# Kernel tuning notes

Hardware: AMD Instinct MI355X
Metric: run time of the kernel (lower is better)

The kernel has to match this reference:

```python
"""One layer of a hybrid autoregressive decoder trunk (Hymba-style parallel head groups).

Inputs:
  x          (BATCH, SEQ, D_MODEL) float32  residual stream
  p          (DEPTH, BATCH, SEQ, 256) float32 per-layer input embeddings
  positions  (BATCH, SEQ) int32 absolute token positions (used by rotary)
  plus all learned parameters (leading DEPTH axis).
Output: (BATCH, SEQ, D_MODEL).

Per layer (DeepNorm post-norm):
  h   = x @ W_in  -> [q | k | v | conv_a | conv_gate]
  att = sliding-window GQA (window 128, per-head sinks, partial rotary) on q,k,v
  cnv = Conformer conv group: GLU -> causal depthwise conv(31) -> LayerNorm -> swish
  x   = LN1(alpha * x + concat(att, cnv) @ W_out)
  r   = alpha * x + PEER(x)
  x   = LN2(r + sigmoid(r @ W_gate) * (p[i] @ W_ple))
"""
import jax, jax.numpy as jnp
from jax import lax

D_MODEL = 1024
BATCH = 16
SEQ = 2048
DEPTH = 1

N_Q_HEADS = 8
N_KV_HEADS = 2
HEAD_DIM = 64
ATTN_WIDTH = N_Q_HEADS * HEAD_DIM
KV_WIDTH = N_KV_HEADS * HEAD_DIM
WINDOW = 128
BLOCK = 128
ROPE_THETA = 500000.0
ROPE_DIM = HEAD_DIM // 4
CONV_WIDTH = D_MODEL - ATTN_WIDTH
CONV_WIDTH_K = 31
MIX_WIDTH = ATTN_WIDTH + CONV_WIDTH
IN_WIDTH = ATTN_WIDTH + 2 * KV_WIDTH + 2 * CONV_WIDTH
PEER_HEADS = 8
N_KEYS = 128
N_EXPERTS = N_KEYS * N_KEYS
PEER_QUERY_DIM = 256
PEER_HALF = PEER_QUERY_DIM // 2
PEER_TOPK = 16
PEER_CHUNK = 128
PLE_DIM = 256
DEEPNORM_ALPHA = (2 * DEPTH) ** 0.25
DEEPNORM_BETA = (8 * DEPTH) ** -0.25
LN_EPS = 1e-5
NEG_INF = -1e30


def layer_norm(x, g, b):
    xf = x.astype(jnp.float32)
    mu = jnp.mean(xf, axis=-1, keepdims=True)
    var = jnp.mean(jnp.square(xf - mu), axis=-1, keepdims=True)
    y = (xf - mu) * lax.rsqrt(var + LN_EPS) * g.astype(jnp.float32) + b.astype(jnp.float32)
    return y.astype(x.dtype)


def partial_rotary(t, positions):
    half = ROPE_DIM // 2
    inv_freq = ROPE_THETA ** (-jnp.arange(half, dtype=jnp.float32) * (2.0 / ROPE_DIM))
    ang = positions.astype(jnp.float32)[..., None] * inv_freq
    cos = jnp.cos(ang)[:, :, None, :]
    sin = jnp.sin(ang)[:, :, None, :]
    tr = t[..., :ROPE_DIM].astype(jnp.float32)
    t1, t2 = tr[..., :half], tr[..., half:]
    rot = jnp.concatenate([t1 * cos - t2 * sin, t2 * cos + t1 * sin], axis=-1).astype(t.dtype)
    return jnp.concatenate([rot, t[..., ROPE_DIM:]], axis=-1)


def sliding_window_attention(q, k, v, sinks):
    b, s = q.shape[0], q.shape[1]
    nb = s // BLOCK
    g = N_Q_HEADS // N_KV_HEADS
    qb = q.reshape(b, nb, BLOCK, N_KV_HEADS, g, HEAD_DIM)

    def band(t):
        tp = jnp.pad(t, ((0, 0), (BLOCK, 0), (0, 0), (0, 0)))
        tp = tp.reshape(b, nb + 1, BLOCK, N_KV_HEADS, HEAD_DIM)
        return jnp.concatenate([tp[:, :-1], tp[:, 1:]], axis=2)

    kb, vb = band(k), band(v)
    scores = jnp.einsum('bnqkgd,bnskd->bnkgqs', qb, kb).astype(jnp.float32) * (HEAD_DIM ** -0.5)
    qi = jnp.arange(BLOCK)[:, None]
    si = jnp.arange(2 * BLOCK)[None, :]
    diff = qi + BLOCK - si
    blk = jnp.arange(nb)[:, None, None]
    valid = (diff >= 0) & (diff < WINDOW) & (blk * BLOCK - BLOCK + si[None] >= 0)
    scores = jnp.where(valid[None, :, None, None], scores, NEG_INF)
    sink = sinks.astype(jnp.float32).reshape(1, 1, N_KV_HEADS, g, 1, 1)
    m = jnp.maximum(jnp.max(scores, axis=-1, keepdims=True), sink)
    e = jnp.exp(scores - m)
    denom = jnp.sum(e, axis=-1, keepdims=True) + jnp.exp(sink - m)
    probs = (e / denom).astype(v.dtype)
    out = jnp.einsum('bnkgqs,bnskd->bnqkgd', probs, vb)
    return out.reshape(b, s, ATTN_WIDTH)


def conv_group(a, gate, conv_w, conv_b, ln_g, ln_b):
    h = a * jax.nn.sigmoid(gate)
    h = lax.conv_general_dilated(
        h, conv_w[:, None, :].astype(h.dtype), window_strides=(1,),
        padding=((CONV_WIDTH_K - 1, 0),),
        dimension_numbers=('NWC', 'WIO', 'NWC'),
        feature_group_count=CONV_WIDTH) + conv_b
    h = layer_norm(h, ln_g, ln_b)
    return jax.nn.silu(h)


def peer(x, w_query, sub_keys, u_table, v_table):
    b, s, d = x.shape
    t = b * s
    xt = x.reshape(t, d)
    q = (xt @ w_query).reshape(t, PEER_HEADS, 2, PEER_HALF)
    sc = jnp.einsum('thpc,hpnc->thpn', q, sub_keys).astype(jnp.float32)
    top_s, top_i = lax.top_k(sc, PEER_TOPK)
    cand = top_s[:, :, 0, :, None] + top_s[:, :, 1, None, :]
    best_s, best_c = lax.top_k(cand.reshape(t, PEER_HEADS, PEER_TOPK * PEER_TOPK), PEER_TOPK)
    i1 = jnp.take_along_axis(top_i[:, :, 0], best_c // PEER_TOPK, axis=-1)
    i2 = jnp.take_along_axis(top_i[:, :, 1], best_c % PEER_TOPK, axis=-1)
    n_chunks = t // PEER_CHUNK
    ids = (i1 * N_KEYS + i2).reshape(n_chunks, PEER_CHUNK, PEER_HEADS * PEER_TOPK)
    gates = jax.nn.softmax(best_s, axis=-1).astype(x.dtype).reshape(n_chunks, PEER_CHUNK, PEER_HEADS * PEER_TOPK)
    xc = xt.reshape(n_chunks, PEER_CHUNK, d)

    def chunk(args):
        xk, idk, gk = args
        u = jnp.take(u_table, idk, axis=0)
        h = jnp.einsum('cd,ced->ce', xk, u)
        act = jax.nn.gelu(h, approximate=False) * gk
        return jnp.einsum('ce,ced->cd', act, jnp.take(v_table, idk, axis=0))

    out = lax.map(chunk, (xc, ids, gates))
    return out.reshape(b, s, d)


def setup_inputs(seed: int = 0) -> dict:
    key = jax.random.key(seed)
    ks = jax.random.split(key, 24)
    f32 = jnp.float32
    nrm = lambda k, shape, scale: jax.random.normal(k, shape, f32) * scale
    x = jax.random.normal(ks[0], (BATCH, SEQ, D_MODEL), f32)
    p = jax.random.normal(ks[1], (DEPTH, BATCH, SEQ, PLE_DIM), f32)
    offsets = jax.random.randint(ks[2], (BATCH,), 0, 1024, dtype=jnp.int32)
    positions = (offsets[:, None] + jnp.arange(SEQ, dtype=jnp.int32)[None, :]).astype(jnp.int32)
    return {
        "x": x,
        "p": p,
        "positions": positions,
        "w_in": nrm(ks[3], (DEPTH, D_MODEL, IN_WIDTH), D_MODEL ** -0.5),
        "sinks": nrm(ks[4], (DEPTH, N_Q_HEADS), 0.5),
        "conv_w": nrm(ks[5], (DEPTH, CONV_WIDTH_K, CONV_WIDTH), CONV_WIDTH_K ** -0.5),
        "conv_b": nrm(ks[6], (DEPTH, CONV_WIDTH), 0.01),
        "conv_ln_g": 1.0 + nrm(ks[7], (DEPTH, CONV_WIDTH), 0.02),
        "conv_ln_b": nrm(ks[8], (DEPTH, CONV_WIDTH), 0.01),
        "w_out": nrm(ks[9], (DEPTH, MIX_WIDTH, D_MODEL), DEEPNORM_BETA * MIX_WIDTH ** -0.5),
        "ln1_g": 1.0 + nrm(ks[10], (DEPTH, D_MODEL), 0.02),
        "ln1_b": nrm(ks[11], (DEPTH, D_MODEL), 0.01),
        "peer_query": nrm(ks[12], (DEPTH, D_MODEL, PEER_HEADS * PEER_QUERY_DIM), D_MODEL ** -0.5),
        "peer_keys": nrm(ks[13], (DEPTH, PEER_HEADS, 2, N_KEYS, PEER_HALF), PEER_HALF ** -0.5),
        "peer_u": nrm(ks[14], (DEPTH, N_EXPERTS, D_MODEL), D_MODEL ** -0.5),
        "peer_v": nrm(ks[15], (DEPTH, N_EXPERTS, D_MODEL), DEEPNORM_BETA * PEER_HEADS ** -0.5),
        "ple_proj": nrm(ks[16], (DEPTH, PLE_DIM, D_MODEL), DEEPNORM_BETA * PLE_DIM ** -0.5),
        "ple_gate": nrm(ks[17], (DEPTH, D_MODEL, D_MODEL), D_MODEL ** -0.5),
        "ln2_g": 1.0 + nrm(ks[18], (DEPTH, D_MODEL), 0.02),
        "ln2_b": nrm(ks[19], (DEPTH, D_MODEL), 0.01),
    }


def reference(x, p, positions, w_in, sinks, conv_w, conv_b, conv_ln_g, conv_ln_b, w_out,
              ln1_g, ln1_b, peer_query, peer_keys, peer_u, peer_v, ple_proj, ple_gate,
              ln2_g, ln2_b):
    b, s, _ = x.shape
    splits = [ATTN_WIDTH, ATTN_WIDTH + KV_WIDTH, ATTN_WIDTH + 2 * KV_WIDTH,
              ATTN_WIDTH + 2 * KV_WIDTH + CONV_WIDTH]
    for i in range(DEPTH):
        h = x @ w_in[i]
        q, k, v, ca, cg = jnp.split(h, splits, axis=-1)
        q = partial_rotary(q.reshape(b, s, N_Q_HEADS, HEAD_DIM), positions)
        k = partial_rotary(k.reshape(b, s, N_KV_HEADS, HEAD_DIM), positions)
        v = v.reshape(b, s, N_KV_HEADS, HEAD_DIM)
        attn = sliding_window_attention(q, k, v, sinks[i])
        conv = conv_group(ca, cg, conv_w[i], conv_b[i], conv_ln_g[i], conv_ln_b[i])
        mixed = jnp.concatenate([attn, conv], axis=-1) @ w_out[i]
        x = layer_norm(DEEPNORM_ALPHA * x + mixed, ln1_g[i], ln1_b[i])
        r = DEEPNORM_ALPHA * x + peer(x, peer_query[i], peer_keys[i], peer_u[i], peer_v[i])
        e = jax.nn.sigmoid(r @ ple_gate[i]) * (p[i] @ ple_proj[i])
        x = layer_norm(r + e, ln2_g[i], ln2_b[i])
    return x
```

## Files before the change

kernel.hip:

```cpp
#include <hip/hip_runtime.h>
#include <stdint.h>
#include <cstdio>

typedef unsigned short bf16_t;
typedef short bf16x8 __attribute__((ext_vector_type(8)));
typedef float f32x4 __attribute__((ext_vector_type(4)));
typedef unsigned u32x4 __attribute__((ext_vector_type(4)));
typedef float f32x2 __attribute__((ext_vector_type(2)));
typedef long i64;

#define T_TOK 32768
#define SEQ 2048
#define DM 1024
#define INW 1792
#define ALPHA 1.189207115002721f
#define LN_EPS 1e-5f

__device__ __forceinline__ bf16_t f2bf(float f) {
    unsigned u = __float_as_uint(f);
    u += 0x7fffu + ((u >> 16) & 1u);
    return (bf16_t)(u >> 16);
}
__device__ __forceinline__ float bf2f(bf16_t b) { return __uint_as_float(((unsigned)b) << 16); }
__device__ __forceinline__ float bflo(unsigned w) { return __uint_as_float(w << 16); }
__device__ __forceinline__ float bfhi(unsigned w) { return __uint_as_float(w & 0xffff0000u); }
__device__ __forceinline__ unsigned pack2(float a, float b) { return (unsigned)f2bf(a) | ((unsigned)f2bf(b) << 16); }

__device__ __forceinline__ float sigmul(float x, float g) { return x * __builtin_amdgcn_rcpf(1.0f + __expf(-g)); }
__device__ __forceinline__ float wave_sum(float v) {
#pragma unroll
    for (int o = 32; o >= 1; o >>= 1) v += __shfl_xor(v, o);
    return v;
}

struct Params {
    const float *x, *p; const int* pos;
    const float *w_in, *sinks, *conv_w, *conv_b, *cln_g, *cln_b, *w_out, *ln1_g, *ln1_b;
    const float *wq, *keys, *pu, *pv, *ple_proj, *ple_gate, *ln2_g, *ln2_b;
    float* out;
    bf16_t *xb, *pb, *WinT, *WoutT, *WgT, *WpT, *keysb, *Wqb, *MT, *hb, *mixb, *rb;
    float *y1, *gates, *rope, *stats, *wgb;
    bf16_t *y1b, *yext, *mext; unsigned* cb2;
    bf16_t* sc2;
    bf16_t* hp;
    int *ids;
    unsigned char *u8, *v8;
    unsigned* bar;
};

__device__ void cvt_rows(const float* __restrict__ src, bf16_t* __restrict__ dst, size_t n) {
    const size_t nv = n / 8, gs = (size_t)gridDim.x * blockDim.x;
    for (size_t i = (size_t)blockIdx.x * blockDim.x + threadIdx.x; i < nv; i += 4 * gs) {
        f32x4 a[4], b[4];
#pragma unroll
        for (int q = 0; q < 4; ++q) { const size_t k = (i + q * gs < nv) ? i + q * gs : i; a[q] = ((const f32x4*)src)[2 * k]; b[q] = ((const f32x4*)src)[2 * k + 1]; }
#pragma unroll
        for (int q = 0; q < 4; ++q) {
            if (i + q * gs < nv) {
                u32x4 o; o[0] = pack2(a[q][0], a[q][1]); o[1] = pack2(a[q][2], a[q][3]); o[2] = pack2(b[q][0], b[q][1]); o[3] = pack2(b[q][2], b[q][3]);
                ((u32x4*)dst)[i + q * gs] = o;
            }
        }
    }
}
__device__ __forceinline__ int win_row(int n) {
    if (n < 768) return n;
    const int isg = n >= 1280 ? 1 : 0, c = n - (isg ? 1280 : 768);
    const int tt = c >> 6, wc = (c >> 5) & 1, k2 = (c >> 4) & 1, rest = c & 15;
    return 768 + 128 * tt + wc * 64 + (k2 * 2 + isg) * 16 + rest;
}
template <bool WIN = false>
__device__ void transpose_cvt(const float* __restrict__ W, bf16_t* __restrict__ Wt, int K, int N, float* tile  ) {
    const int tk = K / 64, tn = N / 64;
    const int tid = threadIdx.x;
    for (int t = blockIdx.x; t < tk * tn; t += gridDim.x) {
        const int k0 = (t / tn) * 64, n0 = (t % tn) * 64;
        f32x4 v[4];
#pragma unroll
        for (int i = 0; i < 4; ++i) v[i] = *(const f32x4*)(W + (size_t)(k0 + (tid >> 4) + 16 * i) * N + n0 + (tid & 15) * 4);
        __syncthreads();
#pragma unroll
        for (int i = 0; i < 4; ++i)
#pragma unroll
            for (int j = 0; j < 4; ++j) tile[((tid >> 4) + 16 * i) * 65 + (tid & 15) * 4 + j] = v[i][j];
        __syncthreads();
        const int n = tid >> 2, kc = (tid & 3) * 16;
        u32x4 o0, o1;
#pragma unroll
        for (int q = 0; q < 4; ++q) {
            o0[q] = pack2(tile[(kc + 2 * q) * 65 + n], tile[(kc + 2 * q + 1) * 65 + n]);
            o1[q] = pack2(tile[(kc + 8 + 2 * q) * 65 + n], tile[(kc + 8 + 2 * q + 1) * 65 + n]);
        }
        const int nd = WIN ? win_row(n0 + n) : n0 + n;
        *(u32x4*)(Wt + (size_t)nd * K + k0 + kc) = o0;
        *(u32x4*)(Wt + (size_t)nd * K + k0 + kc + 8) = o1;
    }
}
__device__ void cvt_wq_fold(const Params& p, unsigned char* smem) {
    for (int i = blockIdx.x * 256 + threadIdx.x; i < DM * 256; i += gridDim.x * 256) {
        const int d = i >> 8, c8 = (i & 255) * 8;
        const float gd = p.ln1_g[d];
        const f32x4 a = *(const f32x4*)(p.wq + (size_t)d * 2048 + c8), b = *(const f32x4*)(p.wq + (size_t)d * 2048 + c8 + 4);
        u32x4 o; o[0] = pack2(a[0] * gd, a[1] * gd); o[1] = pack2(a[2] * gd, a[3] * gd); o[2] = pack2(b[0] * gd, b[1] * gd); o[3] = pack2(b[2] * gd, b[3] * gd);
        *(u32x4*)(p.Wqb + (size_t)d * 2048 + c8) = o;
    }
    float* red = (float*)smem;
    const int lane = threadIdx.x & 63, wid = threadIdx.x >> 6;
    for (int cb = blockIdx.x; cb < 512; cb += gridDim.x) {
        f32x4 sg = {0.f, 0.f, 0.f, 0.f}, sb = {0.f, 0.f, 0.f, 0.f};
#pragma unroll
        for (int q = 0; q < 4; ++q) {
            const int d = threadIdx.x * 4 + q;
            const f32x4 v = *(const f32x4*)(p.wq + (size_t)d * 2048 + cb * 4);
            sg += v * p.ln1_g[d]; sb += v * p.ln1_b[d];
        }
        __syncthreads();
#pragma unroll
        for (int q = 0; q < 4; ++q) {
            const float a = wave_sum(sg[q]), b = wave_sum(sb[q]);
            if (lane == 0) { red[wid * 8 + q] = a; red[wid * 8 + 4 + q] = b; }
        }
        __syncthreads();
        if (threadIdx.x < 8) {
            const float t = (red[threadIdx.x] + red[8 + threadIdx.x]) + (red[16 + threadIdx.x] + red[24 + threadIdx.x]);
            p.wgb[(threadIdx.x >> 2) * 2048 + cb * 4 + (threadIdx.x & 3)] = t;
        }
    }
}
template <bool FOLD>
__device__ void cvt_table_fp8(const Params& p, const float* __restrict__ src, unsigned char* __restrict__ dst, bf16_t* __restrict__ scl, int rows) {
    const int lane = threadIdx.x & 63, wid = threadIdx.x >> 6;
    const int nw = gridDim.x * 4;
    for (int r0 = blockIdx.x * 4 + wid; r0 < rows; r0 += 4 * nw) {
        f32x4 v[4][4];
#pragma unroll
        for (int q = 0; q < 4; ++q) {
            const int r = (r0 + q * nw < rows) ? r0 + q * nw : r0;
            const float* sr = src + (size_t)r * DM + lane * 16;
#pragma unroll
            for (int k = 0; k < 4; ++k) v[q][k] = *(const f32x4*)(sr + 4 * k);
        }
        f32x4 gv[4], bv[4];
        if (FOLD) {
#pragma unroll
            for (int k = 0; k < 4; ++k) { gv[k] = *(const f32x4*)(p.ln1_g + lane * 16 + 4 * k); bv[k] = *(const f32x4*)(p.ln1_b + lane * 16 + 4 * k); }
        }
#pragma unroll
        for (int q = 0; q < 4; ++q) {
            const int r = r0 + q * nw;
            if (FOLD) {
                float cu = 0.f, bu = 0.f;
#pragma unroll
                for (int k = 0; k < 4; ++k) { bu += (bv[k][0] * v[q][k][0] + bv[k][1] * v[q][k][1]) + (bv[k][2] * v[q][k][2] + bv[k][3] * v[q][k][3]); v[q][k] = v[q][k] * gv[k]; cu += (v[q][k][0] + v[q][k][1]) + (v[q][k][2] + v[q][k][3]); }
                cu = wave_sum(cu); bu = wave_sum(bu);
                if (lane == 0 && r < rows) p.cb2[r] = pack2(cu, bu);
            }
            float m = 0.f;
#pragma unroll
            for (int k = 0; k < 4; ++k)
#pragma unroll
                for (int i = 0; i < 4; ++i) m = fmaxf(m, fabsf(v[q][k][i]));
#pragma unroll
            for (int o = 32; o >= 1; o >>= 1) m = fmaxf(m, __shfl_xor(m, o));
            int ex = (m > 0.f) ? (8 - (int)((__float_as_uint(m) >> 23) & 0xffu) + 127 - ((__float_as_uint(m) & 0x7fffffu) > 0x600000u ? 1 : 0)) : 0;
            ex = min(max(ex, -100), 100);
            const float sc = __uint_as_float((unsigned)(127 + ex) << 23);
            u32x4 w;
#pragma unroll
            for (int k = 0; k < 4; ++k)
                w[k] = __builtin_amdgcn_cvt_pk_fp8_f32(v[q][k][2] * sc, v[q][k][3] * sc, __builtin_amdgcn_cvt_pk_fp8_f32(v[q][k][0] * sc, v[q][k][1] * sc, 0, false), true);
            if (r < rows) {
                *(u32x4*)(dst + (size_t)(lane >> 3) * (16384 * 128) + (size_t)r * 128 + (lane & 7) * 16) = w;
                if (lane == 0) scl[2 * r] = (bf16_t)(((unsigned)(127 - ex) << 23) >> 16);
            }
        }
    }
}
__device__ void ph_prep(const Params& p, unsigned char* smem) {
    float* tile = (float*)smem;
    cvt_rows(p.x, p.xb, (size_t)T_TOK * DM);
    cvt_rows(p.p, p.pb, (size_t)T_TOK * 256);
    cvt_table_fp8<true>(p, p.pu, p.u8, p.sc2, 16384);
    cvt_table_fp8<false>(p, p.pv, p.v8, p.sc2 + 1, 16384);
    cvt_rows(p.keys, p.keysb, (size_t)16 * 128 * 128);
    for (int i = blockIdx.x * 256 + threadIdx.x; i < T_TOK * 8; i += gridDim.x * 256) {
        const int t = i >> 3, j = i & 7;
        const float inv = powf(500000.0f, -(float)j * 0.125f);
        float sn, cs; sincosf((float)p.pos[t] * inv, &sn, &cs);
        p.rope[t * 16 + j] = cs; p.rope[t * 16 + 8 + j] = sn;
    }
    transpose_cvt<true>(p.w_in, p.WinT, DM, INW, tile);
    transpose_cvt(p.w_out, p.WoutT, DM, DM, tile);
    cvt_wq_fold(p, smem);
    transpose_cvt(p.ple_gate, p.WgT, DM, DM, tile);
    transpose_cvt(p.ple_proj, p.WpT, 256, DM, tile);
}

#define LDS_AS __attribute__((address_space(3)))
#define GEMM_STAGE 32768
template <bool PRE = false, bool NEXT = false>
__device__ __forceinline__ void gemm128(const bf16_t* __restrict__ A, int lda, const bf16_t* __restrict__ Bt, int ldb, int K,
                                        unsigned char* smem, f32x4 (&acc)[4][4],
                                        const bf16_t* __restrict__ nA = nullptr, int nlda = 0, const bf16_t* __restrict__ nB = nullptr, int nldb = 0) {
    LDS_AS unsigned char* lds = (LDS_AS unsigned char*)smem;
    const int tid = threadIdx.x, lane = tid & 63, wid = __builtin_amdgcn_readfirstlane(tid >> 6);
    const int wr = wid >> 1, wc = wid & 1, fr = lane & 15, fq = lane >> 4;
    const int nk = K / 64;
    const int prow = lane >> 3, pc = (lane & 7) ^ prow;
    const bf16_t* gA = A + (size_t)(wid * 32 + prow) * lda + pc * 8;
    const bf16_t* gB = Bt + (size_t)(wid * 32 + prow) * ldb + pc * 8;
    const size_t a8 = (size_t)8 * lda, b8 = (size_t)8 * ldb;
#define GEMM_ISSUE(kt, st) do { \
        _Pragma("unroll") for (int _i = 0; _i < 4; ++_i) { \
            __builtin_amdgcn_global_load_lds((const unsigned*)(gA + _i * a8 + (size_t)(kt) * 64), (LDS_AS unsigned*)(lds + (st) * GEMM_STAGE + (wid * 4 + _i) * 1024), 16, 0, 0); \
            __builtin_amdgcn_global_load_lds((const unsigned*)(gB + _i * b8 + (size_t)(kt) * 64), (LDS_AS unsigned*)(lds + (st) * GEMM_STAGE + 16384 + (wid * 4 + _i) * 1024), 16, 0, 0); \
        } } while (0)
    const int swz0 = ((0 * 4 + fq) ^ (fr & 7)) * 16, swz1 = ((1 * 4 + fq) ^ (fr & 7)) * 16;
    const int aoff = (wr * 64 + fr) * 128, boff = 16384 + (wc * 64 + fr) * 128;
    if (!PRE) GEMM_ISSUE(0, 0);
#pragma unroll 1
    for (int kt = 0; kt < nk; ++kt) {
        const int st = kt & 1;
        asm volatile("s_waitcnt vmcnt(0)" ::: "memory");
        __builtin_amdgcn_s_barrier();
        asm volatile("" ::: "memory");
        if (kt + 1 < nk) GEMM_ISSUE(kt + 1, st ^ 1);
        else if (NEXT) {
            const bf16_t* qA = nA + (size_t)(wid * 32 + prow) * nlda + pc * 8;
            const bf16_t* qB = nB + (size_t)(wid * 32 + prow) * nldb + pc * 8;
#pragma unroll
            for (int _i = 0; _i < 4; ++_i) {
                __builtin_amdgcn_global_load_lds((const unsigned*)(qA + (size_t)(_i * 8) * nlda), (LDS_AS unsigned*)(lds + (wid * 4 + _i) * 1024), 16, 0, 0);
                __builtin_amdgcn_global_load_lds((const unsigned*)(qB + (size_t)(_i * 8) * nldb), (LDS_AS unsigned*)(lds + 16384 + (wid * 4 + _i) * 1024), 16, 0, 0);
            }
        }
        const LDS_AS unsigned char* sb = lds + st * GEMM_STAGE;
        bf16x8 af0[4], bf0[4], af1[4], bf1[4];
#pragma unroll
        for (int mi = 0; mi < 4; ++mi) af0[mi] = *(const LDS_AS bf16x8*)(sb + aoff + mi * 2048 + swz0);
#pragma unroll
        for (int ni = 0; ni < 4; ++ni) bf0[ni] = *(const LDS_AS bf16x8*)(sb + boff + ni * 2048 + swz0);
#pragma unroll
        for (int mi = 0; mi < 4; ++mi) af1[mi] = *(const LDS_AS bf16x8*)(sb + aoff + mi * 2048 + swz1);
#pragma unroll
        for (int ni = 0; ni < 4; ++ni) bf1[ni] = *(const LDS_AS bf16x8*)(sb + boff + ni * 2048 + swz1);
#pragma unroll
        for (int mi = 0; mi < 4; ++mi)
#pragma unroll
            for (int ni = 0; ni < 4; ++ni)
                acc[mi][ni] = __builtin_amdgcn_mfma_f32_16x16x32_bf16(bf0[ni], af0[mi], acc[mi][ni], 0, 0, 0);
#pragma unroll
        for (int mi = 0; mi < 4; ++mi)
#pragma unroll
            for (int ni = 0; ni < 4; ++ni)
                acc[mi][ni] = __builtin_amdgcn_mfma_f32_16x16x32_bf16(bf1[ni], af1[mi], acc[mi][ni], 0, 0, 0);
        __builtin_amdgcn_sched_group_barrier(0x100, 8, 0);
#pragma unroll
        for (int q = 0; q < 8; ++q) { __builtin_amdgcn_sched_group_barrier(0x008, 2, 0); __builtin_amdgcn_sched_group_barrier(0x100, 1, 0); }
        __builtin_amdgcn_sched_group_barrier(0x008, 16, 0);
        asm volatile("s_waitcnt lgkmcnt(0)" ::: "memory");
        __builtin_amdgcn_s_barrier();
        asm volatile("" ::: "memory");
    }
#undef GEMM_ISSUE
}
#define GW_STAGE 24576
__device__ __forceinline__ void gemmW(const bf16_t* __restrict__ A, int lda, const bf16_t* __restrict__ Bt, int ldb, int K,
                                      unsigned char* smem, f32x4 (&acc)[4][8]) {
    LDS_AS unsigned char* lds = (LDS_AS unsigned char*)smem;
    const int tid = threadIdx.x, lane = tid & 63, wid = __builtin_amdgcn_readfirstlane(tid >> 6);
    const int wr = wid >> 1, wc = wid & 1, fr = lane & 15, fq = lane >> 4;
    const int nk = K / 32;
    const int prow = lane >> 2, pc = (lane & 3) ^ ((4 - ((prow >> 2) & 3)) & 3);
    const bf16_t* gA = A + (size_t)(wid * 32 + prow) * lda + pc * 8;
    const bf16_t* gB = Bt + (size_t)(wid * 64 + prow) * ldb + pc * 8;
    const size_t a16 = (size_t)16 * lda, b16 = (size_t)16 * ldb;
#define GW_ISSUE(kt, st) do { \
        _Pragma("unroll") for (int _i = 0; _i < 2; ++_i) \
            __builtin_amdgcn_global_load_lds((const unsigned*)(gA + _i * a16 + (size_t)(kt) * 32), (LDS_AS unsigned*)(lds + (st) * GW_STAGE + (wid * 2 + _i) * 1024), 16, 0, 0); \
        _Pragma("unroll") for (int _i = 0; _i < 4; ++_i) \
            __builtin_amdgcn_global_load_lds((const unsigned*)(gB + _i * b16 + (size_t)(kt) * 32), (LDS_AS unsigned*)(lds + (st) * GW_STAGE + 8192 + (wid * 4 + _i) * 1024), 16, 0, 0); \
        } while (0)
    const int swz = (fq ^ ((4 - ((fr >> 2) & 3)) & 3)) * 16;
    const int aoff = (wr * 64 + fr) * 64 + swz, boff = 8192 + (wc * 128 + fr) * 64 + swz;
    GW_ISSUE(0, 0);
#pragma unroll 1
    for (int kt = 0; kt < nk; ++kt) {
        const int st = kt & 1;
        asm volatile("s_waitcnt vmcnt(0)" ::: "memory");
        __builtin_amdgcn_s_barrier();
        asm volatile("" ::: "memory");
        if (kt + 1 < nk) GW_ISSUE(kt + 1, st ^ 1);
        const LDS_AS unsigned char* sb = lds + st * GW_STAGE;
        bf16x8 af[4], bfr[8];
#pragma unroll
        for (int mi = 0; mi < 4; ++mi) af[mi] = *(const LDS_AS bf16x8*)(sb + aoff + mi * 1024);
#pragma unroll
        for (int ni = 0; ni < 8; ++ni) bfr[ni] = *(const LDS_AS bf16x8*)(sb + boff + ni * 1024);
#pragma unroll
        for (int ni = 0; ni < 8; ++ni)
#pragma unroll
            for (int mi = 0; mi < 4; ++mi)
                acc[mi][ni] = __builtin_amdgcn_mfma_f32_16x16x32_bf16(bfr[ni], af[mi], acc[mi][ni], 0, 0, 0);
        asm volatile("s_waitcnt lgkmcnt(0)" ::: "memory");
        __builtin_amdgcn_s_barrier();
        asm volatile("" ::: "memory");
    }
#undef GW_ISSUE
}
__device__ __forceinline__ void zero_accw(f32x4 (&acc)[4][8]) {
#pragma unroll
    for (int a = 0; a < 4; ++a)
#pragma unroll
        for (int b = 0; b < 8; ++b) acc[a][b] = (f32x4){0.f, 0.f, 0.f, 0.f};
}
__device__ __forceinline__ void zero_acc(f32x4 (&acc)[4][4]) {
#pragma unroll
    for (int a = 0; a < 4; ++a)
#pragma unroll
        for (int b = 0; b < 4; ++b) acc[a][b] = (f32x4){0.f, 0.f, 0.f, 0.f};
}
#define GEMM_SMEM (2 * GEMM_STAGE)

__device__ void ph_gemm_in(const Params& p, unsigned char* smem, const int vb) {
    const int ntn = INW / 128;
    const int tid = threadIdx.x, lane = tid & 63, wid = tid >> 6, wr = wid >> 1, wc = wid & 1, fr = lane & 15, fq = lane >> 4;
    const int ntiles = (T_TOK / 128) * ntn;
    bool pre = false;
    for (int t = vb; t < ntiles; t += gridDim.x) {
        const int m0 = (t / ntn) * 128, n0 = (t % ntn) * 128;
        const int tn = t + gridDim.x;
        const bool has_next = tn < ntiles;
        const bf16_t* nA = p.xb + (size_t)((has_next ? tn : t) / ntn) * 128 * DM;
        const bf16_t* nB = p.WinT + (size_t)((has_next ? tn : t) % ntn) * 128 * DM;
        f32x4 acc[4][4]; zero_acc(acc);
        if (pre) { if (has_next) gemm128<true, true>(p.xb + (size_t)m0 * DM, DM, p.WinT + (size_t)n0 * DM, DM, DM, smem, acc, nA, DM, nB, DM);
                   else          gemm128<true, false>(p.xb + (size_t)m0 * DM, DM, p.WinT + (size_t)n0 * DM, DM, DM, smem, acc); }
        else     { if (has_next) gemm128<false, true>(p.xb + (size_t)m0 * DM, DM, p.WinT + (size_t)n0 * DM, DM, DM, smem, acc, nA, DM, nB, DM);
                   else          gemm128<false, false>(p.xb + (size_t)m0 * DM, DM, p.WinT + (size_t)n0 * DM, DM, DM, smem, acc); }
        pre = has_next;
        if (n0 >= 768) {
            const int cb = ((n0 - 768) >> 7) * 64 + wc * 32 + fq * 4;
#pragma unroll
            for (int mi = 0; mi < 4; ++mi) {
                const int row = m0 + wr * 64 + mi * 16 + fr;
#pragma unroll
                for (int k2 = 0; k2 < 2; ++k2) {
                    const f32x4 a = acc[mi][2 * k2], gt = acc[mi][2 * k2 + 1];
                    uint2 o; o.x = pack2(sigmul(a[0], gt[0]), sigmul(a[1], gt[1])); o.y = pack2(sigmul(a[2], gt[2]), sigmul(a[3], gt[3]));
                    *(uint2*)(p.hb + (size_t)row * INW + 768 + cb + k2 * 16) = o;
                }
            }
        } else {
#pragma unroll
        for (int mi = 0; mi < 4; ++mi) {
            const int row = m0 + wr * 64 + mi * 16 + fr;
#pragma unroll
            for (int ni = 0; ni < 4; ++ni) {
                const int col0 = n0 + wc * 64 + ni * 16;
                f32x4 v = acc[mi][ni];
                if (col0 < 640 && (col0 & 63) == 0) {
                    const f32x4 cs = *(const f32x4*)(p.rope + (size_t)row * 16 + (fq & 1) * 4), sn = *(const f32x4*)(p.rope + (size_t)row * 16 + 8 + (fq & 1) * 4);
#pragma unroll
                    for (int r = 0; r < 4; ++r) {
                        const float other = __shfl_xor(v[r], 32);
                        v[r] = (fq < 2) ? (v[r] * cs[r] - other * sn[r]) : (v[r] * cs[r] + other * sn[r]);
                    }
                }
                uint2 o; o.x = pack2(v[0], v[1]); o.y = pack2(v[2], v[3]);
                *(uint2*)(p.hb + (size_t)row * INW + col0 + fq * 4) = o;
            }
        }
        }
    }
}

#define ASTR 72
#define VSTR 260
typedef float f32x16 __attribute__((ext_vector_type(16)));
typedef unsigned u32x2 __attribute__((ext_vector_type(2)));
__device__ void ph_attn(const Params& p, unsigned char* smem, const int vb) {
    bf16_t* sK = (bf16_t*)smem;
    bf16_t* sVt = sK + 256 * ASTR;
    const int tid = threadIdx.x, lane = tid & 63, wid = tid >> 6, r32 = lane & 31, hh = lane >> 5;
    const float C1 = 0.125f * 1.4426950408889634f, LOG2E = 1.4426950408889634f;
    for (int u = vb; u < 16 * 16 * 2; u += gridDim.x) {
        const int kvh = u & 1, nb = (u >> 1) & 15, b = u >> 5;
        __syncthreads();
        for (int c = tid; c < 256 * 8; c += 256) {
            const int li = c >> 3, kc = c & 7;
            const int pos = nb * 128 - 128 + li;
            u32x4 kv = {0u, 0u, 0u, 0u}, vv = {0u, 0u, 0u, 0u};
            if (pos >= 0) {
                const bf16_t* base = p.hb + (size_t)(b * SEQ + pos) * INW;
                kv = *(const u32x4*)(base + 512 + kvh * 64 + kc * 8);
                vv = *(const u32x4*)(base + 640 + kvh * 64 + kc * 8);
            }
            *(u32x4*)(sK + li * ASTR + kc * 8) = kv;
#pragma unroll
            for (int i = 0; i < 4; ++i) {
                sVt[(kc * 8 + 2 * i) * VSTR + li] = (bf16_t)(vv[i] & 0xffffu);
                sVt[(kc * 8 + 2 * i + 1) * VSTR + li] = (bf16_t)(vv[i] >> 16);
            }
        }
        __syncthreads();
        const int hq = kvh * 4 + wid;
        const float sink2 = p.sinks[hq] * LOG2E;
        bf16x8 qn[4];
        {
            const size_t tr0 = (size_t)(b * SEQ + nb * 128 + r32);
#pragma unroll
            for (int ks = 0; ks < 4; ++ks) qn[ks] = *(const bf16x8*)(p.hb + tr0 * INW + hq * 64 + ks * 16 + hh * 8);
        }
#pragma unroll 1
        for (int qt = 0; qt < 4; ++qt) {
            const size_t trow = (size_t)(b * SEQ + nb * 128 + qt * 32 + r32);
            bf16x8 qf[4];
#pragma unroll
            for (int ks = 0; ks < 4; ++ks) qf[ks] = qn[ks];
            {
                const size_t trn = (size_t)(b * SEQ + nb * 128 + (qt < 3 ? qt + 1 : qt) * 32 + r32);
#pragma unroll
                for (int ks = 0; ks < 4; ++ks) qn[ks] = *(const bf16x8*)(p.hb + trn * INW + hq * 64 + ks * 16 + hh * 8);
            }
            f32x16 S[5];
#pragma unroll
            for (int j = 0; j < 5; ++j) {
#pragma unroll
                for (int r = 0; r < 16; ++r) S[j][r] = 0.f;
#pragma unroll
                for (int ks = 0; ks < 4; ++ks) {
                    const bf16x8 a = *(const bf16x8*)(sK + ((qt + j) * 32 + r32) * ASTR + ks * 16 + hh * 8);
                    S[j] = __builtin_amdgcn_mfma_f32_32x32x16_bf16(a, qf[ks], S[j], 0, 0, 0);
                }
            }
            float m2 = sink2;
#pragma unroll
            for (int j = 0; j < 5; ++j) {
                const bool tile_ok = (nb > 0) || (qt + j >= 4);
#pragma unroll
                for (int r = 0; r < 16; ++r) {
                    const int kl = (r & 3) + 8 * (r >> 2) + 4 * hh;
                    bool ok = tile_ok;
                    if (j == 0) ok = ok && (kl > r32);
                    if (j == 4) ok = ok && (kl <= r32);
                    const float t = ok ? S[j][r] * C1 : -1.0e30f;
                    S[j][r] = t;
                    m2 = fmaxf(m2, t);
                }
            }
            m2 = fmaxf(m2, __shfl_xor(m2, 32));
            float l = 0.f;
#pragma unroll
            for (int j = 0; j < 5; ++j)
#pragma unroll
                for (int r = 0; r < 16; ++r) { const float e = __builtin_amdgcn_exp2f(S[j][r] - m2); S[j][r] = e; l += e; }
            l += __shfl_xor(l, 32);
            l += __builtin_amdgcn_exp2f(sink2 - m2);
            f32x16 O[2];
#pragma unroll
            for (int dt = 0; dt < 2; ++dt)
#pragma unroll
                for (int r = 0; r < 16; ++r) O[dt][r] = 0.f;
#pragma unroll
            for (int j = 0; j < 5; ++j)
#pragma unroll
                for (int s2 = 0; s2 < 2; ++s2) {
                    u32x4 pw;
#pragma unroll
                    for (int k = 0; k < 4; ++k) pw[k] = pack2(S[j][8 * s2 + 2 * k], S[j][8 * s2 + 2 * k + 1]);
                    const bf16x8 pf = __builtin_bit_cast(bf16x8, pw);
                    const int kbase = (qt + j) * 32 + 16 * s2 + 4 * hh;
#pragma unroll
                    for (int dt = 0; dt < 2; ++dt) {
                        const bf16_t* vp = sVt + (dt * 32 + r32) * VSTR + kbase;
                        const u32x2 v0 = *(const u32x2*)(vp), v1 = *(const u32x2*)(vp + 8);
                        const u32x4 vw = {v0[0], v0[1], v1[0], v1[1]};
                        O[dt] = __builtin_amdgcn_mfma_f32_32x32x16_bf16(__builtin_bit_cast(bf16x8, vw), pf, O[dt], 0, 0, 0);
                    }
                }
            const float il = __builtin_amdgcn_rcpf(l);
#pragma unroll
            for (int dt = 0; dt < 2; ++dt)
#pragma unroll
                for (int g = 0; g < 4; ++g) {
                    u32x2 w;
                    w[0] = pack2(O[dt][4 * g] * il, O[dt][4 * g + 1] * il);
                    w[1] = pack2(O[dt][4 * g + 2] * il, O[dt][4 * g + 3] * il);
                    *(u32x2*)(p.mixb + trow * DM + hq * 64 + dt * 32 + 8 * g + 4 * hh) = w;
                }
        }
    }
}

#define CV_ROWS 62
__device__ void ph_conv(const Params& p, unsigned char* smem, const int vb) {
    bf16_t* gl = (bf16_t*)smem;
    float* red = (float*)(smem + CV_ROWS * 1024);
    const int tid = threadIdx.x, lane = tid & 63, wid = tid >> 6;
    const f32x2 lg = *(const f32x2*)(p.cln_g + 2 * tid), lb = *(const f32x2*)(p.cln_b + 2 * tid);
    for (int u = vb; u < T_TOK / 32; u += gridDim.x) {
        const int tok0 = u * 32, s0 = tok0 & (SEQ - 1);
        __syncthreads();
#pragma unroll 1
        for (int bt = 0; bt < 2; ++bt) {
            u32x4 av[8];
#pragma unroll
            for (int it = 0; it < 8; ++it) {
                const int ch = tid + (bt * 8 + it) * 256, row = min(ch >> 6, CV_ROWS - 1), k = ch & 63;
                const int rr = (s0 - 30 + row >= 0) ? row : 30;
                av[it] = *(const u32x4*)(p.hb + (size_t)(tok0 - 30 + rr) * INW + 768 + k * 8);
            }
#pragma unroll
            for (int it = 0; it < 8; ++it) {
                const int ch = tid + (bt * 8 + it) * 256, row = ch >> 6, k = ch & 63;
                const bool ok = (s0 - 30 + row >= 0);
                const u32x4 o = ok ? av[it] : (u32x4){0u, 0u, 0u, 0u};
                if (row < CV_ROWS) *(u32x4*)(gl + row * 512 + k * 8) = o;
            }
        }
        __syncthreads();
        float w0[31], w1[31];
#pragma unroll
        for (int k = 0; k < 31; ++k) { const f32x2 wv = *(const f32x2*)(p.conv_w + k * 512 + 2 * tid); w0[k] = wv.x; w1[k] = wv.y; }
        const f32x2 bias = *(const f32x2*)(p.conv_b + 2 * tid);
#pragma unroll 1
        for (int jh = 0; jh < 2; ++jh) {
            float a0[16], a1[16];
#pragma unroll
            for (int jl = 0; jl < 16; ++jl) { a0[jl] = bias.x; a1[jl] = bias.y; }
            const bf16_t* gp = gl + (jh * 16) * 512 + 2 * tid;
#pragma unroll
            for (int il = 0; il < 46; ++il) {
                const unsigned gw = *(const unsigned*)(gp + il * 512);
                const float g0 = bflo(gw), g1 = bfhi(gw);
#pragma unroll
                for (int jl = 0; jl < 16; ++jl)
                    if (il - jl >= 0 && il - jl <= 30) { a0[jl] += w0[il - jl] * g0; a1[jl] += w1[il - jl] * g1; }
                if ((il & 3) == 3) __builtin_amdgcn_sched_barrier(0);
            }
            float v[32];
#pragma unroll
            for (int jl = 0; jl < 16; ++jl) { v[jl] = a0[jl] + a1[jl]; v[16 + jl] = a0[jl] * a0[jl] + a1[jl] * a1[jl]; }
#pragma unroll
            for (int st = 16; st >= 1; st >>= 1) {
                const bool up = (lane & st) != 0;
#pragma unroll
                for (int i2 = 0; i2 < st; ++i2) {
                    const float keep = up ? v[i2 + st] : v[i2], send = up ? v[i2] : v[i2 + st];
                    v[i2] = keep + __shfl_xor(send, st);
                }
            }
            const float tot = v[0] + __shfl_xor(v[0], 32);
            __syncthreads();
            if (lane < 32) red[wid * 32 + lane] = tot;
            __syncthreads();
#pragma unroll
            for (int jl = 0; jl < 16; ++jl) {
                const float sm = (red[jl] + red[32 + jl]) + (red[64 + jl] + red[96 + jl]);
                const float sq = (red[16 + jl] + red[48 + jl]) + (red[80 + jl] + red[112 + jl]);
                const float mu = sm * (1.0f / 512.0f);
                const float rstd = rsqrtf(fmaxf(sq * (1.0f / 512.0f) - mu * mu, 0.f) + LN_EPS);
                const float y0 = (a0[jl] - mu) * rstd * lg.x + lb.x, y1 = (a1[jl] - mu) * rstd * lg.y + lb.y;
                *(unsigned*)(p.mixb + (size_t)(tok0 + jh * 16 + jl) * DM + 512 + 2 * tid) = pack2(sigmul(y0, y0), sigmul(y1, y1));
            }
        }
    }
}

__device__ void ph_gemm_out(const Params& p, unsigned char* smem, const int vb) {
    const int ntn = DM / 256;
    const int tid = threadIdx.x, lane = tid & 63, wid = tid >> 6, wr = wid >> 1, wc = wid & 1, fr = lane & 15, fq = lane >> 4;
    for (int t = vb; t < (T_TOK / 128) * ntn; t += gridDim.x) {
        const int m0 = (t / ntn) * 128, n0 = (t % ntn) * 256;
        f32x4 acc[4][8]; zero_accw(acc);
        u32x2 xq[2][8];
#define GO_XLD(mi, buf) do { const int _row = m0 + wr * 64 + (mi) * 16 + fr; \
            _Pragma("unroll") for (int _ni = 0; _ni < 8; ++_ni) xq[buf][_ni] = *(const u32x2*)(p.xb + (size_t)_row * DM + n0 + wc * 128 + _ni * 16 + fq * 4); } while (0)
        gemmW(p.mixb + (size_t)m0 * DM, DM, p.WoutT + (size_t)n0 * DM, DM, DM, smem, acc);
        GO_XLD(0, 0);
#pragma unroll
        for (int mi = 0; mi < 4; ++mi) {
            const int row = m0 + wr * 64 + mi * 16 + fr;
            if (mi < 3) GO_XLD(mi + 1, (mi + 1) & 1);
            float sm = 0.f, sq = 0.f;
#pragma unroll
            for (int ni = 0; ni < 8; ++ni) {
                const int col = n0 + wc * 128 + ni * 16 + fq * 4;
                const u32x2 xw = xq[mi & 1][ni];
                const f32x4 xv = {bflo(xw[0]), bfhi(xw[0]), bflo(xw[1]), bfhi(xw[1])};
                const f32x4 y = xv * ALPHA + acc[mi][ni];
                sm += (y[0] + y[1]) + (y[2] + y[3]); sq += (y[0] * y[0] + y[1] * y[1]) + (y[2] * y[2] + y[3] * y[3]);
                u32x2 o; o[0] = pack2(y[0], y[1]); o[1] = pack2(y[2], y[3]);
                *(u32x2*)(p.y1b + (size_t)row * DM + col) = o;
            }
            sm += __shfl_xor(sm, 16); sq += __shfl_xor(sq, 16); sm += __shfl_xor(sm, 32); sq += __shfl_xor(sq, 32);
            if (fq == 0) *(f32x2*)(p.stats + (size_t)row * 16 + ((n0 >> 8) * 2 + wc) * 2) = (f32x2){sm, sq};
        }
    }
}

__device__ __forceinline__ void ln_row(const float* __restrict__ src, const float* __restrict__ g, const float* __restrict__ bta,
                                       float* __restrict__ dstf, bf16_t* __restrict__ dstb, int lane) {
    f32x4 v[4]; float s = 0.f;
#pragma unroll
    for (int i = 0; i < 4; ++i) { v[i] = *(const f32x4*)(src + i * 256 + lane * 4); s += (v[i][0] + v[i][1]) + (v[i][2] + v[i][3]); }
    const float mu = wave_sum(s) * (1.0f / 1024.0f);
    float q = 0.f;
#pragma unroll
    for (int i = 0; i < 4; ++i) { const f32x4 d = v[i] - mu; q += (d[0] * d[0] + d[1] * d[1]) + (d[2] * d[2] + d[3] * d[3]); }
    const float rstd = rsqrtf(wave_sum(q) * (1.0f / 1024.0f) + LN_EPS);
#pragma unroll
    for (int i = 0; i < 4; ++i) {
        const f32x4 gg = *(const f32x4*)(g + i * 256 + lane * 4), bb = *(const f32x4*)(bta + i * 256 + lane * 4);
        const f32x4 y = (v[i] - mu) * rstd * gg + bb;
        if (dstf) *(f32x4*)(dstf + i * 256 + lane * 4) = y;
        if (dstb) { uint2 o; o.x = pack2(y[0], y[1]); o.y = pack2(y[2], y[3]); *(uint2*)(dstb + i * 256 + lane * 4) = o; }
    }
}
__device__ void ph_ln2(const Params& p, const int vb) {
    const int lane = threadIdx.x & 63, wid = threadIdx.x >> 6;
    for (int r = vb * 4 + wid; r < T_TOK; r += gridDim.x * 4)
        ln_row(p.out + (size_t)r * DM, p.ln2_g, p.ln2_b, p.out + (size_t)r * DM, (bf16_t*)nullptr, lane);
}

#define QSTR 136
__device__ __forceinline__ int f2key(float f) { const int b = __float_as_int(f); return b ^ ((b >> 31) & 0x7fffffff); }
__device__ __forceinline__ float key2f(int k) { return __int_as_float(k ^ ((k >> 31) & 0x7fffffff)); }
__device__ __forceinline__ void sort16_desc(int (&a)[16]) {
#pragma unroll
    for (int lk = 1; lk <= 4; ++lk) {
#pragma unroll
        for (int lj = lk - 1; lj >= 0; --lj) {
            const int k = 1 << lk, j = 1 << lj;
#pragma unroll
            for (int i = 0; i < 16; ++i) {
                const int l = i ^ j;
                if (l > i) {
                    const int hi = max(a[i], a[l]), lo = min(a[i], a[l]);
                    if ((i & k) == 0) { a[i] = hi; a[l] = lo; } else { a[i] = lo; a[l] = hi; }
                }
            }
        }
    }
}
__device__ __forceinline__ void merge_top16(int (&a)[16], const int (&b)[16]) {
#pragma unroll
    for (int i = 0; i < 16; ++i) a[i] = max(a[i], b[15 - i]);
#pragma unroll
    for (int lj = 3; lj >= 0; --lj) {
        const int j = 1 << lj;
#pragma unroll
        for (int i = 0; i < 16; ++i) {
            const int l = i ^ j;
            if (l > i) { const int hi = max(a[i], a[l]), lo = min(a[i], a[l]); a[i] = hi; a[l] = lo; }
        }
    }
}
__device__ __forceinline__ void top16_of_64(int (&v)[4][16]) {
    sort16_desc(v[0]); sort16_desc(v[1]); sort16_desc(v[2]); sort16_desc(v[3]);
    merge_top16(v[0], v[1]); merge_top16(v[0], v[2]); merge_top16(v[0], v[3]);
}

__device__ void ph_mprep(const Params& p, unsigned char* smem, const int vb) {
    if (vb < 8) {
        const int n = vb * 256 + threadIdx.x, hp = n >> 7;
        const float* kr = p.keys + (size_t)n * 128;
        float a = 0.f, b = 0.f;
        for (int c4 = 0; c4 < 128; c4 += 4) {
            const f32x4 kv = *(const f32x4*)(kr + c4), wg = *(const f32x4*)(p.wgb + hp * 128 + c4), wb = *(const f32x4*)(p.wgb + 2048 + hp * 128 + c4);
            a += (kv[0] * wg[0] + kv[1] * wg[1]) + (kv[2] * wg[2] + kv[3] * wg[3]);
            b += (kv[0] * wb[0] + kv[1] * wb[1]) + (kv[2] * wb[2] + kv[3] * wb[3]);
        }
        u32x4 c0 = {pack2(a, b), 0u, 0u, 0u}; const u32x4 z4 = {0u, 0u, 0u, 0u};
        u32x4* me = (u32x4*)(p.mext + (size_t)n * 32);
        me[0] = c0; me[1] = z4; me[2] = z4; me[3] = z4;
    }
    const int tid = threadIdx.x, lane = tid & 63, wid = tid >> 6, wr = wid >> 1, wc = wid & 1, fr = lane & 15, fq = lane >> 4;
    for (int t = vb; t < 16 * 8; t += gridDim.x) {
        const int hp = t >> 3, d0 = (t & 7) * 128;
        f32x4 acc[4][4]; zero_acc(acc);
        gemm128(p.keysb + (size_t)hp * 128 * 128, 128, p.Wqb + (size_t)d0 * 2048 + hp * 128, 2048, 128, smem, acc);
#pragma unroll
        for (int mi = 0; mi < 4; ++mi)
#pragma unroll
            for (int ni = 0; ni < 4; ++ni) {
                uint2 o; o.x = pack2(acc[mi][ni][0], acc[mi][ni][1]); o.y = pack2(acc[mi][ni][2], acc[mi][ni][3]);
                *(uint2*)(p.MT + (size_t)(hp * 128 + wr * 64 + mi * 16 + fr) * DM + d0 + wc * 64 + ni * 16 + fq * 4) = o;
            }
    }
}

__device__ __forceinline__ void route_topk(const f32x16 (&S)[8], int pp, int hh, int (&K)[16]) {
    int v[4][16];
#pragma unroll
    for (int mt = 0; mt < 4; ++mt)
#pragma unroll
        for (int r = 0; r < 16; ++r) {
            const int n = mt * 32 + (r & 3) + 8 * (r >> 2) + 4 * hh;
            v[mt][r] = (f2key(S[pp * 4 + mt][r]) & ~0x7F) | (127 - n);
        }
    top16_of_64(v);
    int o[16];
#pragma unroll
    for (int i = 0; i < 16; ++i) o[i] = __shfl_xor(v[0][i], 32);
    merge_top16(v[0], o);
#pragma unroll
    for (int i = 0; i < 16; ++i) K[i] = v[0][i];
}
#define RT_STEPS 33
template <bool PRE, bool NEXT>
__device__ __forceinline__ void route_gemm(const Params& p, unsigned char* smem, int m0, int h, f32x16 (&S)[8], int nm0, int nh, int& sp) {
    LDS_AS unsigned char* lds = (LDS_AS unsigned char*)smem;
    const int tid = threadIdx.x, lane = tid & 63, wid = __builtin_amdgcn_readfirstlane(tid >> 6);
    const int r32 = lane & 31, hh = lane >> 5;
    const int prow = lane >> 2, pc = (lane & 3) ^ ((4 - ((prow >> 2) & 3)) & 3);
    const bf16_t* gA = p.y1b + (size_t)(m0 + wid * 32 + prow) * DM + pc * 8;
    const bf16_t* gB = p.MT + (size_t)(h * 256 + wid * 64 + prow) * DM + pc * 8;
    const bf16_t* eA = p.yext + (size_t)(m0 + wid * 32 + prow) * 32 + pc * 8;
    const bf16_t* eB = p.mext + (size_t)(h * 256 + wid * 64 + prow) * 32 + pc * 8;
    const size_t r16 = (size_t)16 * DM;
#define RH_ISSUE_AT(pa, sa, pb, sb_, st) do { \
        _Pragma("unroll") for (int _i = 0; _i < 2; ++_i) \
            __builtin_amdgcn_global_load_lds((const unsigned*)((pa) + _i * (sa)), (LDS_AS unsigned*)(lds + (st) * GW_STAGE + (wid * 2 + _i) * 1024), 16, 0, 0); \
        _Pragma("unroll") for (int _i = 0; _i < 4; ++_i) \
            __builtin_amdgcn_global_load_lds((const unsigned*)((pb) + _i * (sb_)), (LDS_AS unsigned*)(lds + (st) * GW_STAGE + 8192 + (wid * 4 + _i) * 1024), 16, 0, 0); \
        } while (0)
#pragma unroll
    for (int mt = 0; mt < 8; ++mt)
#pragma unroll
        for (int r = 0; r < 16; ++r) S[mt][r] = 0.f;
    const int fx = (4 - ((r32 >> 2) & 3)) & 3;
    const int toff = (wid * 32 + r32) * 64, koff = 8192 + r32 * 64;
    if (!PRE) RH_ISSUE_AT(gA, r16, gB, r16, sp);
#pragma unroll 1
    for (int kt = 0; kt < RT_STEPS; ++kt) {
        const int st = (kt + sp) & 1;
        asm volatile("s_waitcnt vmcnt(0)" ::: "memory");
        __builtin_amdgcn_s_barrier();
        asm volatile("" ::: "memory");
        if (kt + 1 < RT_STEPS - 1) RH_ISSUE_AT(gA + (size_t)(kt + 1) * 32, r16, gB + (size_t)(kt + 1) * 32, r16, st ^ 1);
        else if (kt + 1 == RT_STEPS - 1) RH_ISSUE_AT(eA, (size_t)(16 * 32), eB, (size_t)(16 * 32), st ^ 1);
        else if (NEXT) {
            const bf16_t* qA = p.y1b + (size_t)(nm0 + wid * 32 + prow) * DM + pc * 8;
            const bf16_t* qB = p.MT + (size_t)(nh * 256 + wid * 64 + prow) * DM + pc * 8;
            RH_ISSUE_AT(qA, r16, qB, r16, st ^ 1);
        }
        const LDS_AS unsigned char* sb = lds + st * GW_STAGE;
#pragma unroll
        for (int k16 = 0; k16 < 2; ++k16) {
            const int sw = ((k16 * 2 + hh) ^ fx) * 16;
            const bf16x8 b = *(const LDS_AS bf16x8*)(sb + toff + sw);
#pragma unroll
            for (int mt = 0; mt < 8; ++mt) {
                const bf16x8 a = *(const LDS_AS bf16x8*)(sb + koff + mt * 2048 + sw);
                S[mt] = __builtin_amdgcn_mfma_f32_32x32x16_bf16(a, b, S[mt], 0, 0, 0);
            }
        }
        asm volatile("s_waitcnt lgkmcnt(0)" ::: "memory");
        __builtin_amdgcn_s_barrier();
        asm volatile("" ::: "memory");
    }
    sp ^= (RT_STEPS & 1);
#undef RH_ISSUE_AT
}

__device__ void ph_route(const Params& p, unsigned char* smem, const int vb) {
    const int tid = threadIdx.x, lane = tid & 63, wid = tid >> 6;
    const int r32 = lane & 31, hh = lane >> 5;
    const int hmask = -hh;
    int* KL = (int*)(smem + 2 * GW_STAGE + (size_t)wid * 32 * 33 * 4);
    const int nunits = (T_TOK / 128) * 8;
    bool pre = false; int sp = 0;
    for (int u = vb; u < nunits; u += gridDim.x) {
        const int m0 = (u >> 3) * 128, h = u & 7;
        const int un = u + gridDim.x;
        const bool has_next = un < nunits;
        const int nm0 = ((has_next ? un : u) >> 3) * 128, nh = (has_next ? un : u) & 7;
        float mu, rstd;
        {
            const float* stp = p.stats + (size_t)(m0 + wid * 32 + r32) * 16;
            const f32x4 a = *(const f32x4*)(stp), b = *(const f32x4*)(stp + 4), c4 = *(const f32x4*)(stp + 8), d = *(const f32x4*)(stp + 12);
            const float sm = (a[0] + a[2]) + (b[0] + b[2]) + (c4[0] + c4[2]) + (d[0] + d[2]);
            const float sq = (a[1] + a[3]) + (b[1] + b[3]) + (c4[1] + c4[3]) + (d[1] + d[3]);
            mu = sm * (1.0f / 1024.0f);
            rstd = rsqrtf(fmaxf(sq * (1.0f / 1024.0f) - mu * mu, 0.f) + LN_EPS);
        }
        {
            bf16_t* ye = p.yext + (size_t)(m0 + wid * 32 + r32) * 32 + hh * 16;
            const u32x4 z4 = {0u, 0u, 0u, 0u};
            u32x4 c0 = z4; if (hh == 0) c0[0] = pack2(-mu, __builtin_amdgcn_rcpf(rstd));
            *(u32x4*)(ye) = c0; *(u32x4*)(ye + 8) = z4;
        }
        f32x16 S[8];
        if (pre) { if (has_next) route_gemm<true, true>(p, smem, m0, h, S, nm0, nh, sp); else route_gemm<true, false>(p, smem, m0, h, S, nm0, nh, sp); }
        else     { if (has_next) route_gemm<false, true>(p, smem, m0, h, S, nm0, nh, sp); else route_gemm<false, false>(p, smem, m0, h, S, nm0, nh, sp); }
        int K0[16], K1[16];
        route_topk(S, 0, hh, K0);
        route_topk(S, 1, hh, K1);
        pre = has_next;
#pragma unroll
        for (int i = 0; i < 16; ++i) KL[r32 * 33 + hh * 16 + i] = K0[i] ^ ((K0[i] ^ K1[i]) & hmask);
        float s1[16], s2[16];
#pragma unroll
        for (int i = 0; i < 16; ++i) { s1[i] = key2f(K0[i] & ~0x7F); s2[i] = key2f(K1[i] & ~0x7F); }
        int c[4][16];
#pragma unroll
        for (int i = 0; i < 16; ++i)
#pragma unroll
            for (int j = 0; j < 16; ++j)
                if ((i + 1) * (j + 1) <= 16) {
                    constexpr int OFFS[16] = {0, 16, 24, 29, 33, 36, 38, 40, 42, 43, 44, 45, 46, 47, 48, 49};
                    const int q = OFFS[i] + j;
                    c[q >> 4][q & 15] = (f2key(s1[i] + s2[j]) & ~0xFF) | (255 - (i * 16 + j));
                }
#pragma unroll
        for (int qq = 50; qq < 64; ++qq) c[qq >> 4][qq & 15] = (int)0x80000000;
        top16_of_64(c);
        const float mx = key2f(c[0][0] & ~0xFF);
        float e[16]; float den = 0.f;
#pragma unroll
        for (int i = 0; i < 16; ++i) { e[i] = __expf(rstd * (key2f(c[0][i] & ~0xFF) - mx)); den += e[i]; }
        const float inv = __builtin_amdgcn_rcpf(den);
        const size_t ob = (size_t)(m0 + wid * 32 + r32) * 128 + h * 16 + hh * 8;
        int idv[8]; float gv[8];
#pragma unroll
        for (int qq = 0; qq < 8; ++qq) {
            const int F = c[0][qq] ^ ((c[0][qq] ^ c[0][8 + qq]) & hmask);
            gv[qq] = __int_as_float(__float_as_int(e[qq]) ^ ((__float_as_int(e[qq]) ^ __float_as_int(e[8 + qq])) & hmask)) * inv;
            const int idx = 255 - (F & 0xFF);
            const int k0 = KL[r32 * 33 + (idx >> 4)], k1 = KL[r32 * 33 + 16 + (idx & 15)];
            idv[qq] = (127 - (k0 & 0x7F)) * 128 + (127 - (k1 & 0x7F));
        }
        *(int4*)(p.ids + ob) = make_int4(idv[0], idv[1], idv[2], idv[3]);
        *(int4*)(p.ids + ob + 4) = make_int4(idv[4], idv[5], idv[6], idv[7]);
        *(float4*)(p.gates + ob) = make_float4(gv[0], gv[1], gv[2], gv[3]);
        *(float4*)(p.gates + ob + 4) = make_float4(gv[4], gv[5], gv[6], gv[7]);
    }
}

__device__ __forceinline__ float gelu_gate(float h, float g) { return 0.5f * h * (1.0f + erff(h * 0.70710678118654752f)) * g; }

__device__ void ph_peer_u(const Params& p, unsigned char* smem, const int vb) {
    const int lane = threadIdx.x & 63, wid = __builtin_amdgcn_readfirstlane(threadIdx.x >> 6);
    const int q = lane >> 3, c = lane & 7, j = lane & 15, kb = lane >> 4;
    const int nlb = gridDim.x >> 3, s = vb / nlb, lb = vb - s * nlb;
    const int stride = nlb * 4, t0 = lb * 4 + wid;
    const int ntok = (T_TOK - t0 + stride - 1) / stride;
    if (ntok <= 0) return;
    LDS_AS unsigned char* wb = (LDS_AS unsigned char*)smem + wid * 18432;
    LDS_AS unsigned char* ring = wb + 16384;
    const unsigned char* ubase = p.u8 + (size_t)s * (16384 * 128) + ((c ^ q) * 16);
    const unsigned char* ubase1 = p.u8 + (size_t)s * (16384 * 128) + ((c ^ q ^ 1) * 16);
    const unsigned char* rsrc; unsigned rstr;
    if (lane < 32) { rsrc = (const unsigned char*)p.ids + lane * 16; rstr = 512; }
    else if (lane < 48) { rsrc = (const unsigned char*)p.y1b + s * 256 + (lane - 32) * 16; rstr = 2048; }
    else { rsrc = (const unsigned char*)p.stats + ((2 * s + 1) >> 2) * 16; rstr = 64; }
#define PM_TOK(n) (t0 + ((n) < ntok ? (n) : ntok - 1) * stride)
#define PM_RING(n) do { if (lane < 49) __builtin_amdgcn_global_load_lds((const unsigned*)(rsrc + (size_t)PM_TOK(n) * rstr), (LDS_AS unsigned*)(ring + ((n) & 1) * 1024), 16, 0, 0); } while (0)
#define PM_IDS(n, ia, ib) do { const LDS_AS u32x4* _q = (const LDS_AS u32x4*)(ring + ((n) & 1) * 1024 + q * 32); \
        const u32x4 _a0 = _q[0], _a1 = _q[1], _b0 = _q[16], _b1 = _q[17]; \
        ia[0] = _a0[0]; ia[1] = _a0[1]; ia[2] = _a0[2]; ia[3] = _a0[3]; ia[4] = _a1[0]; ia[5] = _a1[1]; ia[6] = _a1[2]; ia[7] = _a1[3]; \
        ib[0] = _b0[0]; ib[1] = _b0[1]; ib[2] = _b0[2]; ib[3] = _b0[3]; ib[4] = _b1[0]; ib[5] = _b1[1]; ib[6] = _b1[2]; ib[7] = _b1[3]; } while (0)
#define PM_DMA(i, id) __builtin_amdgcn_global_load_lds((const unsigned*)((((i) & 1) ? ubase1 : ubase) + (size_t)(id) * 128), (LDS_AS unsigned*)(wb + (i) * 1024), 16, 0, 0)
    const int key = (j & 7) ^ (j >> 3);
    const LDS_AS unsigned char* brd = wb + j * 128 + (((2 * kb) ^ key) * 16);
    const int bx1 = (key & 1) ? -16 : 16;
    const LDS_AS unsigned char* ard = ring + (j & 1) * 1024 + 832 + kb * 32;
    PM_RING(0); PM_RING(1);
    asm volatile("s_waitcnt vmcnt(0)" ::: "memory");
    {
        unsigned ia[8], ib[8]; PM_IDS(0, ia, ib);
#pragma unroll
        for (int m = 0; m < 4; ++m) { PM_DMA(2 * m, ia[m]); PM_DMA(2 * m + 1, ib[m]); }
#pragma unroll
        for (int m = 4; m < 8; ++m) { PM_DMA(2 * m, ia[m]); PM_DMA(2 * m + 1, ib[m]); }
    }
    const int sqi = ((2 * s + 1) & 3) * 4;
#define PM_XLOAD(nn, xw, ssq) do { const LDS_AS unsigned char* _sl = ring + ((nn) & 1) * 1024; \
        xw = *(const LDS_AS unsigned*)(_sl + 512 + lane * 4); ssq = *(const LDS_AS float*)(_sl + 768 + sqi); } while (0)
#define PM_XCONV(xw, ssq, xq0, xq1, iscv) do { \
        const int _e2 = (int)(__float_as_uint(ssq) >> 23) - 126;              \
        int _eh = (_e2 + 1) >> 1; _eh = _eh < -60 ? -60 : (_eh > 60 ? 60 : _eh);    \
        const float _sc = __uint_as_float((unsigned)(127 + 8 - _eh) << 23); iscv = __uint_as_float((unsigned)(127 - 8 + _eh) << 23); \
        const float _x0 = bflo(xw) * _sc, _x1 = bfhi(xw) * _sc; \
        const unsigned _h8 = (unsigned)__builtin_amdgcn_cvt_pk_fp8_f32(_x0, _x1, 0, false); \
        const f32x2 _hd = __builtin_amdgcn_cvt_pk_f32_fp8((int)_h8, false); \
        const unsigned _l8 = (unsigned)__builtin_amdgcn_cvt_pk_fp8_f32(_x0 - _hd.x, _x1 - _hd.y, 0, false); \
        *(LDS_AS unsigned short*)(ring + 832 + lane * 2) = (unsigned short)_h8; \
        *(LDS_AS unsigned short*)(ring + 1024 + 832 + lane * 2) = (unsigned short)_l8; \
        xq0 = *(const LDS_AS u32x4*)(ard); xq1 = *(const LDS_AS u32x4*)(ard + 16); } while (0)
    u32x4 xc0, xc1; float isc;
    { unsigned xw; float ssq; PM_XLOAD(0, xw, ssq); PM_XCONV(xw, ssq, xc0, xc1, isc); }
#pragma unroll 1
    for (int n = 0; n < ntok; ++n) {
        const int t = t0 + n * stride;
        i64 xa[4];
        xa[0] = (i64)(((unsigned long long)xc0[1] << 32) | xc0[0]); xa[1] = (i64)(((unsigned long long)xc0[3] << 32) | xc0[2]);
        xa[2] = (i64)(((unsigned long long)xc1[1] << 32) | xc1[0]); xa[3] = (i64)(((unsigned long long)xc1[3] << 32) | xc1[2]);
        const float isc_cur = isc;
        f32x4 acc[8];
        asm volatile("s_waitcnt vmcnt(16)" ::: "memory");
        unsigned ia[8], ib[8]; PM_IDS(n + 1, ia, ib);
        asm volatile("s_waitcnt lgkmcnt(0)" ::: "memory");
        PM_RING(n + 2);
        u32x4 bq[2][2]; unsigned xwn; float ssqn; u32x4 xn0, xn1; float iscn;
        asm volatile("s_waitcnt vmcnt(15)" ::: "memory");
        bq[0][0] = *(const LDS_AS u32x4*)(brd); bq[0][1] = *(const LDS_AS u32x4*)(brd + bx1);
#pragma unroll
        for (int m = 0; m < 8; ++m) {
            if (m < 7) {
                asm volatile("s_waitcnt vmcnt(13)" ::: "memory");
                bq[(m + 1) & 1][0] = *(const LDS_AS u32x4*)(brd + (m + 1) * 2048); bq[(m + 1) & 1][1] = *(const LDS_AS u32x4*)(brd + (m + 1) * 2048 + bx1);
                asm volatile("s_waitcnt lgkmcnt(2)" ::: "memory");
            } else {
                asm volatile("s_waitcnt lgkmcnt(0)" ::: "memory");
            }
            PM_DMA(2 * m, ia[m]); PM_DMA(2 * m + 1, ib[m]);
            const u32x4 b0 = bq[m & 1][0], b1 = bq[m & 1][1];
            f32x4 a = {0.f, 0.f, 0.f, 0.f};
            a = __builtin_amdgcn_mfma_f32_16x16x32_fp8_fp8(xa[0], (i64)(((unsigned long long)b0[1] << 32) | b0[0]), a, 0, 0, 0);
            a = __builtin_amdgcn_mfma_f32_16x16x32_fp8_fp8(xa[1], (i64)(((unsigned long long)b0[3] << 32) | b0[2]), a, 0, 0, 0);
            a = __builtin_amdgcn_mfma_f32_16x16x32_fp8_fp8(xa[2], (i64)(((unsigned long long)b1[1] << 32) | b1[0]), a, 0, 0, 0);
            a = __builtin_amdgcn_mfma_f32_16x16x32_fp8_fp8(xa[3], (i64)(((unsigned long long)b1[3] << 32) | b1[2]), a, 0, 0, 0);
            acc[m] = a;
            if (m == 1) PM_XLOAD(n + 1, xwn, ssqn);
            if (m == 4) PM_XCONV(xwn, ssqn, xn0, xn1, iscn);
        }
        if (lane < 16) {
            u32x4 o;
#pragma unroll
            for (int k = 0; k < 4; ++k) o[k] = pack2((acc[2 * k][0] + acc[2 * k][1]) * isc_cur, (acc[2 * k + 1][0] + acc[2 * k + 1][1]) * isc_cur);
            *(u32x4*)(p.hp + ((size_t)t * 8 + s) * 128 + lane * 8) = o;
        }
        xc0 = xn0; xc1 = xn1; isc = iscn;
    }
    asm volatile("s_waitcnt vmcnt(0)" ::: "memory");
}
__device__ void ph_peer_act(const Params& p, unsigned char* smem, const int vb) {
    const int lane = threadIdx.x & 63, wid = threadIdx.x >> 6;
    unsigned* lsc = (unsigned*)smem;
    LDS_AS unsigned char* img = (LDS_AS unsigned char*)smem + 65536 + wid * 256;
    __syncthreads();
    for (int i = threadIdx.x; i < 16384 / 4; i += 256) *(u32x4*)(lsc + 4 * i) = *(const u32x4*)((const unsigned*)p.sc2 + 4 * i);
    __syncthreads();
    const int e0 = 2 * lane, e1 = e0 + 1;
    const int ix0 = (e0 & 3) * 32 + ((e0 >> 2) & 3) * 8 + (e0 >> 4), ix1 = (e1 & 3) * 32 + ((e1 >> 2) & 3) * 8 + (e1 >> 4);
    for (int t = vb * 4 + wid; t < T_TOK; t += gridDim.x * 4) {
        f32x2 h = {0.f, 0.f};
#pragma unroll
        for (int s = 0; s < 8; ++s) { const unsigned w = *(const unsigned*)(p.hp + ((size_t)t * 8 + s) * 128 + 2 * lane); h += (f32x2){bflo(w), bfhi(w)}; }
        f32x2 pq = *(const f32x2*)(p.stats + (size_t)t * 16 + (lane & 7) * 2);
        pq.x += __shfl_xor(pq.x, 1); pq.y += __shfl_xor(pq.y, 1); pq.x += __shfl_xor(pq.x, 2); pq.y += __shfl_xor(pq.y, 2); pq.x += __shfl_xor(pq.x, 4); pq.y += __shfl_xor(pq.y, 4);
        const float mu = pq.x * (1.0f / 1024.0f), rstd = rsqrtf(fmaxf(pq.y * (1.0f / 1024.0f) - mu * mu, 0.f) + LN_EPS);
        int2 id = *(const int2*)(p.ids + (size_t)t * 128 + 2 * lane);
        id.x &= 0x3fff; id.y &= 0x3fff;
        const f32x2 gt = *(const f32x2*)(p.gates + (size_t)t * 128 + 2 * lane);
        const unsigned s0 = lsc[id.x], s1 = lsc[id.y];
        const unsigned c0 = p.cb2[id.x], c1 = p.cb2[id.y];
        f32x2 a;
        a.x = gelu_gate(rstd * (h.x * bflo(s0) - mu * bflo(c0)) + bfhi(c0), gt.x) * bfhi(s0);
        a.y = gelu_gate(rstd * (h.y * bflo(s1) - mu * bflo(c1)) + bfhi(c1), gt.y) * bfhi(s1);
        float am = fmaxf(fabsf(a.x), fabsf(a.y));
#pragma unroll
        for (int o = 32; o >= 1; o >>= 1) am = fmaxf(am, __shfl_xor(am, o));
        int be = (int)(__float_as_uint(am) >> 23); be = be < 20 ? 20 : (be > 240 ? 240 : be);
        const float sc = __uint_as_float((unsigned)(261 - be) << 23);
        const unsigned iscb = (unsigned)(be - 7) << 23;
        const float x0 = a.x * sc, x1 = a.y * sc;
        const unsigned h8 = (unsigned)__builtin_amdgcn_cvt_pk_fp8_f32(x0, x1, 0, false);
        const f32x2 hd = __builtin_amdgcn_cvt_pk_f32_fp8((int)h8, false);
        const unsigned l8 = (unsigned)__builtin_amdgcn_cvt_pk_fp8_f32(x0 - hd.x, x1 - hd.y, 0, false);
        img[ix0] = (unsigned char)h8; img[ix1] = (unsigned char)(h8 >> 8);
        img[128 + ix0] = (unsigned char)l8; img[128 + ix1] = (unsigned char)(l8 >> 8);
        const unsigned iw = *(const LDS_AS unsigned*)(img + lane * 4);
        *(unsigned*)((unsigned char*)p.gates + (size_t)t * 512 + lane * 4) = iw;
        if (lane < 3) {
            const unsigned pb = lane == 0 ? __float_as_uint(mu) : (lane == 1 ? __float_as_uint(rstd) : iscb);
            *(int2*)(p.ids + (size_t)t * 128 + 2 * lane) = make_int2(id.x | (int)(pb & 0xffff0000u), id.y | (int)(pb << 16));
        }
    }
}
typedef int v2i32 __attribute__((ext_vector_type(2)));
__device__ void ph_peer_v(const Params& p, unsigned char* smem, const int vb) {
    const int lane = threadIdx.x & 63, wid = __builtin_amdgcn_readfirstlane(threadIdx.x >> 6);
    const int q = lane >> 3, c = lane & 7, j = lane & 15, kb = lane >> 4;
    const int nlb = gridDim.x >> 3, s = vb / nlb, lb = vb - s * nlb;
    const int stride = nlb * 4, t0 = lb * 4 + wid;
    const int ntok = (T_TOK - t0 + stride - 1) / stride;
    if (ntok <= 0) return;
    LDS_AS unsigned char* wb = (LDS_AS unsigned char*)smem + wid * 18432;
    LDS_AS unsigned char* ring = wb + 16384;
    const unsigned char* vbase = p.v8 + (size_t)s * (16384 * 128) + ((c ^ q) * 16);
    const unsigned char* vbase1 = p.v8 + (size_t)s * (16384 * 128) + ((c ^ q ^ 1) * 16);
    const unsigned char* rsrc; unsigned rstr;
    if (lane < 32) { rsrc = (const unsigned char*)p.ids + lane * 16; rstr = 512; }
    else if (lane < 48) { rsrc = (const unsigned char*)p.gates + (lane - 32) * 16; rstr = 512; }
    else { rsrc = (const unsigned char*)p.y1b + s * 256 + (lane - 48) * 16; rstr = 2048; }
#define PV_RING(n) __builtin_amdgcn_global_load_lds((const unsigned*)(rsrc + (size_t)PM_TOK(n) * rstr), (LDS_AS unsigned*)(ring + ((n) & 1) * 1024), 16, 0, 0)
#define PV_IDS(n, idv) do { const LDS_AS u32x4* _q = (const LDS_AS u32x4*)(ring + ((n) & 1) * 1024 + q * 64); \
        _Pragma("unroll") for (int _k = 0; _k < 4; ++_k) { const u32x4 _v = _q[_k]; idv[4 * _k] = _v[0] & 0x3fffu; idv[4 * _k + 1] = _v[1] & 0x3fffu; idv[4 * _k + 2] = _v[2] & 0x3fffu; idv[4 * _k + 3] = _v[3] & 0x3fffu; } } while (0)
#define PV_DMA(i, id) __builtin_amdgcn_global_load_lds((const unsigned*)((((i) & 1) ? vbase1 : vbase) + (size_t)(id) * 128), (LDS_AS unsigned*)(wb + (i) * 1024), 16, 0, 0)
    const int key = (j >> 1) ^ (kb & 1);
    const LDS_AS unsigned char* tb = wb + (8 * kb + (j >> 1)) * 128 + (j & 1) * 8;
    const LDS_AS unsigned char* ard = ring + 512 + (j & 1) * 128 + kb * 32;
    const int dl = 32 * kb + (j & 1) * 16 + (j & 14), d0 = s * 128 + dl;
    const f32x2 g2 = *(const f32x2*)(p.ln1_g + d0), b2 = *(const f32x2*)(p.ln1_b + d0);
    PV_RING(0); PV_RING(1);
    asm volatile("s_waitcnt vmcnt(0)" ::: "memory");
    {
        unsigned idv[16]; PV_IDS(0, idv);
#pragma unroll
        for (int i = 0; i < 16; ++i) PV_DMA(i, idv[i]);
    }
#define PV_SLOT(nn, q0, q1, h4, h5, yy) do { const LDS_AS unsigned char* _sl = ring + ((nn) & 1) * 1024; \
        q0 = *(const LDS_AS u32x4*)(ard + ((nn) & 1) * 1024); q1 = *(const LDS_AS u32x4*)(ard + ((nn) & 1) * 1024 + 16); \
        h4 = *(const LDS_AS u32x4*)(_sl); h5 = *(const LDS_AS unsigned*)(_sl + 16); yy = *(const LDS_AS unsigned*)(_sl + 768 + dl * 2); } while (0)
    u32x4 xc0, xc1, hc4; unsigned hc5, ywc;
    PV_SLOT(0, xc0, xc1, hc4, hc5, ywc);
#pragma unroll 1
    for (int n = 0; n < ntok; ++n) {
        const int t = t0 + n * stride;
        const u32x4 hd4 = hc4; const unsigned hd5 = hc5, yw = ywc;
        i64 xa[4];
        xa[0] = (i64)(((unsigned long long)xc0[1] << 32) | xc0[0]); xa[1] = (i64)(((unsigned long long)xc0[3] << 32) | xc0[2]);
        xa[2] = (i64)(((unsigned long long)xc1[1] << 32) | xc1[0]); xa[3] = (i64)(((unsigned long long)xc1[3] << 32) | xc1[2]);
        const float mu = __uint_as_float((hd4[0] & 0xffff0000u) | (hd4[1] >> 16)), rs = __uint_as_float((hd4[2] & 0xffff0000u) | (hd4[3] >> 16));
        const float isc = __uint_as_float(hd5 & 0xffff0000u);
        f32x4 acc[8];
#pragma unroll
        for (int ct = 0; ct < 8; ++ct) acc[ct] = (f32x4){0.f, 0.f, 0.f, 0.f};
        asm volatile("s_waitcnt vmcnt(16)" ::: "memory");
        unsigned idv[16]; PV_IDS(n + 1, idv);
        asm volatile("s_waitcnt lgkmcnt(0)" ::: "memory");
        PV_RING(n + 2);
        v2i32 bv[2][8];
        asm volatile("s_waitcnt vmcnt(13)" ::: "memory");
#pragma unroll
        for (int ct = 0; ct < 8; ++ct) bv[0][ct] = __builtin_amdgcn_ds_read_tr8_b64_v2i32((LDS_AS v2i32*)(tb + ((ct ^ key) << 4)));
#pragma unroll
        for (int ks = 0; ks < 4; ++ks) {
            if (ks < 3) {
                asm volatile("s_waitcnt vmcnt(9)" ::: "memory");
#pragma unroll
                for (int ct = 0; ct < 8; ++ct) bv[(ks + 1) & 1][ct] = __builtin_amdgcn_ds_read_tr8_b64_v2i32((LDS_AS v2i32*)(tb + (ks + 1) * 4096 + ((ct ^ key) << 4)));
                asm volatile("s_waitcnt lgkmcnt(8)" ::: "memory");
            } else {
                asm volatile("s_waitcnt lgkmcnt(0)" ::: "memory");
            }
#pragma unroll
            for (int i = 0; i < 4; ++i) PV_DMA(4 * ks + i, idv[4 * ks + i]);
#pragma unroll
            for (int ct = 0; ct < 8; ++ct)
                acc[ct] = __builtin_amdgcn_mfma_f32_16x16x32_fp8_fp8(xa[ks], (i64)(((unsigned long long)(unsigned)bv[ks & 1][ct][1] << 32) | (unsigned)bv[ks & 1][ct][0]), acc[ct], 0, 0, 0);
            if (ks == 1) PV_SLOT(n + 1, xc0, xc1, hc4, hc5, ywc);
        }
        float va, vc;
        {
            const float w0 = acc[0][0] + acc[0][1], w1 = acc[1][0] + acc[1][1], w2 = acc[2][0] + acc[2][1], w3 = acc[3][0] + acc[3][1];
            const float w4 = acc[4][0] + acc[4][1], w5 = acc[5][0] + acc[5][1], w6 = acc[6][0] + acc[6][1], w7 = acc[7][0] + acc[7][1];
            va = kb == 0 ? w0 : (kb == 1 ? w2 : (kb == 2 ? w4 : w6));
            vc = kb == 0 ? w1 : (kb == 1 ? w3 : (kb == 2 ? w5 : w7));
        }
        const bool od = (j & 1) != 0;
        const float got = __shfl_xor(od ? va : vc, 1);
        const float p0 = (od ? got : va) * isc, p1 = (od ? vc : got) * isc;
        const float r0 = ALPHA * ((bflo(yw) - mu) * rs * g2.x + b2.x) + p0, r1 = ALPHA * ((bfhi(yw) - mu) * rs * g2.y + b2.y) + p1;
        *(unsigned*)(p.rb + (size_t)t * DM + d0) = pack2(r0, r1);
    }
    asm volatile("s_waitcnt vmcnt(0)" ::: "memory");
}

__device__ void ph_gemm_ple(const Params& p, unsigned char* smem, const int vb) {
    const int ntn = DM / 128;
    const int tid = threadIdx.x, lane = tid & 63, wid = tid >> 6, wr = wid >> 1, wc = wid & 1, fr = lane & 15, fq = lane >> 4;
    const int ntiles = (T_TOK / 128) * ntn;
    bool pre = false;
    for (int t = vb; t < ntiles; t += gridDim.x) {
        const int m0 = (t / ntn) * 128, n0 = (t % ntn) * 128;
        const int tn = t + gridDim.x;
        const bool has_next = tn < ntiles;
        const bf16_t* nA = p.pb + (size_t)((has_next ? tn : t) / ntn) * 128 * 256;
        const bf16_t* nB = p.WpT + (size_t)((has_next ? tn : t) % ntn) * 128 * 256;
        const bf16_t* gA = p.rb + (size_t)m0 * DM; const bf16_t* gB = p.WgT + (size_t)n0 * DM;
        f32x4 acc[4][4], acc2[4][4]; zero_acc(acc); zero_acc(acc2);
        if (pre) gemm128<true, true>(p.pb + (size_t)m0 * 256, 256, p.WpT + (size_t)n0 * 256, 256, 256, smem, acc2, gA, DM, gB, DM);
        else     gemm128<false, true>(p.pb + (size_t)m0 * 256, 256, p.WpT + (size_t)n0 * 256, 256, 256, smem, acc2, gA, DM, gB, DM);
        if (has_next) gemm128<true, true>(gA, DM, gB, DM, DM, smem, acc, nA, 256, nB, 256);
        else          gemm128<true, false>(gA, DM, gB, DM, DM, smem, acc);
        pre = has_next;
#pragma unroll
        for (int mi = 0; mi < 4; ++mi) {
            const int row = m0 + wr * 64 + mi * 16 + fr;
#pragma unroll
            for (int ni = 0; ni < 4; ++ni) {
                const int col = n0 + wc * 64 + ni * 16 + fq * 4;
                const u32x2 rw = *(const u32x2*)(p.rb + (size_t)row * DM + col);
                f32x4 rv = {bflo(rw[0]), bfhi(rw[0]), bflo(rw[1]), bfhi(rw[1])};
#pragma unroll
                for (int r = 0; r < 4; ++r) rv[r] += sigmul(acc2[mi][ni][r], acc[mi][ni][r]);
                *(f32x4*)(p.out + (size_t)row * DM + col) = rv;
            }
        }
    }
}

#define XB_TMO      128
#define XB_XCNT(j)  (256  + 64 * (j))
#define XB_XSUB(j)  (1280 + 64 * (j))
#define XB_XGEN(j)  (2304 + 64 * (j))
#define XB_TOP      3328
#define XB_TOPGEN   3392
#define XCD_BAR_WORDS 3456
#define XB_SPIN_CAP (1u << 20)
__device__ __forceinline__ unsigned xb_ld(unsigned* p)              { return __hip_atomic_load(p, __ATOMIC_RELAXED, __HIP_MEMORY_SCOPE_AGENT); }
__device__ __forceinline__ unsigned xb_add(unsigned* p, unsigned v) { return __hip_atomic_fetch_add(p, v, __ATOMIC_RELAXED, __HIP_MEMORY_SCOPE_AGENT); }
__device__ __forceinline__ unsigned xb_xcc_id() { return (unsigned)__builtin_amdgcn_s_getreg((3 << 11) | 20) & 0xFu; }
#define XB_SPIN(cond, bar) do { unsigned _sp = 0; while (cond) { __builtin_amdgcn_s_sleep(1); \
    if ((++_sp & 255u) == 0u) { if (xb_ld(&(bar)[XB_TMO])) break; if (_sp > XB_SPIN_CAP) { atomicAdd(&(bar)[XB_TMO], 1u); break; } } } } while (0)
struct XcdBarrier { unsigned* bar; unsigned x; volatile LDS_AS unsigned* st; };
__device__ __forceinline__ XcdBarrier xcd_barrier_post(unsigned* bar, volatile LDS_AS unsigned* st) {
    XcdBarrier b; b.bar = bar; b.x = xb_xcc_id(); b.st = st;
    if (threadIdx.x == 0) st[3] = xb_add(&bar[XB_XCNT(b.x)], 1u);
    return b;
}
__device__ __forceinline__ void xcd_barrier_complete(unsigned* bar, unsigned x, unsigned rank, unsigned& nloc, unsigned& nx, unsigned& vb) {
    const unsigned G = gridDim.x;
    unsigned sum, cnt, mine, sp = 0u; bool even;
    for (;;) {
        sum = 0u; cnt = 0u; mine = 0u; even = true;
#pragma unroll
        for (unsigned j = 0; j < 16; ++j) {
            const unsigned c = xb_ld(&bar[XB_XCNT(j)]); sum += c; cnt += (c > 0u) ? 1u : 0u; mine = (j == x) ? c : mine;
            even = even && (c == ((j < 8u) ? (G >> 3) : 0u));
        }
        if (sum == G) break;
        __builtin_amdgcn_s_sleep(1);
        if ((++sp & 255u) == 0u) { if (xb_ld(&bar[XB_TMO])) break; if (sp > XB_SPIN_CAP) { atomicAdd(&bar[XB_TMO], 1u); break; } }
    }
    nloc = mine > 0u ? mine : 1u; nx = cnt > 0u ? cnt : 1u;
    vb = (even && sum == G && (G & 7u) == 0u) ? (x * (G >> 3) + rank) : blockIdx.x;
}
__device__ __forceinline__ void xcd_barrier(const XcdBarrier& b) {
    asm volatile("s_waitcnt vmcnt(0)" ::: "memory");
    __syncthreads();
    if (threadIdx.x == 0) {
        unsigned* bar = b.bar;
        __builtin_amdgcn_s_waitcnt(0);
        unsigned nloc = b.st[0], nx = b.st[1];
        if (nloc == 0u) { unsigned vb; xcd_barrier_complete(bar, b.x, b.st[3], nloc, nx, vb); b.st[0] = nloc; b.st[1] = nx; b.st[2] = vb; }
        const unsigned old = xb_add(&bar[XB_XSUB(b.x)], 1u);
        const unsigned gen = old / nloc;
        if (old + 1u == (gen + 1u) * nloc) {
            __builtin_amdgcn_fence(__ATOMIC_RELEASE, "agent");
            asm volatile("s_waitcnt vmcnt(0)" ::: "memory");
            const unsigned og = xb_add(&bar[XB_TOP], 1u);
            const unsigned tg = og / nx;
            if (og + 1u == (tg + 1u) * nx) xb_add(&bar[XB_TOPGEN], 1u);
            else XB_SPIN(xb_ld(&bar[XB_TOPGEN]) == tg, bar);
            __builtin_amdgcn_fence(__ATOMIC_ACQUIRE, "agent");
            xb_add(&bar[XB_XGEN(b.x)], 1u);
            asm volatile("s_waitcnt vmcnt(0)" ::: "memory");
        } else {
            XB_SPIN(xb_ld(&bar[XB_XGEN(b.x)]) == gen, bar);
            __builtin_amdgcn_fence(__ATOMIC_ACQUIRE, "agent");
            asm volatile("s_waitcnt vmcnt(0)" ::: "memory");
        }
    }
    __syncthreads();
}

#define SMEM_PHASE (256 * ASTR * 2 * 2)
#define SMEM_BYTES (SMEM_PHASE + 16)
__global__ void __launch_bounds__(256, 2) mega(Params p) {
    __shared__ __attribute__((aligned(16))) unsigned char smem[SMEM_BYTES];
    volatile LDS_AS unsigned* st = (volatile LDS_AS unsigned*)(LDS_AS unsigned char*)(smem + SMEM_PHASE);
    if (threadIdx.x < 4) st[threadIdx.x] = 0u;
    __syncthreads();
    const XcdBarrier gb = xcd_barrier_post(p.bar, st);
    ph_prep(p, smem);            xcd_barrier(gb);
    const int vb = (int)st[2];
    ph_gemm_in(p, smem, vb);     xcd_barrier(gb);
    ph_attn(p, smem, vb);
    ph_conv(p, smem, vb);        xcd_barrier(gb);
    ph_mprep(p, smem, vb);
    ph_gemm_out(p, smem, vb);    xcd_barrier(gb);
    ph_route(p, smem, vb);       xcd_barrier(gb);
    ph_peer_u(p, smem, vb);      xcd_barrier(gb);
    ph_peer_act(p, smem, vb);    xcd_barrier(gb);
    ph_peer_v(p, smem, vb);      xcd_barrier(gb);
    ph_gemm_ple(p, smem, vb);    xcd_barrier(gb);
    ph_ln2(p, vb);
}

extern "C" void kernel_launch(void* const* d_in, const int* in_sizes, int n_in, void* d_out, int out_size, void* d_ws, size_t ws_size,
                              hipStream_t stream) {
    Params p{};
    p.x = (const float*)d_in[0]; p.p = (const float*)d_in[1]; p.pos = (const int*)d_in[2];
    p.w_in = (const float*)d_in[3]; p.sinks = (const float*)d_in[4]; p.conv_w = (const float*)d_in[5]; p.conv_b = (const float*)d_in[6];
    p.cln_g = (const float*)d_in[7]; p.cln_b = (const float*)d_in[8]; p.w_out = (const float*)d_in[9]; p.ln1_g = (const float*)d_in[10];
    p.ln1_b = (const float*)d_in[11]; p.wq = (const float*)d_in[12]; p.keys = (const float*)d_in[13]; p.pu = (const float*)d_in[14];
    p.pv = (const float*)d_in[15]; p.ple_proj = (const float*)d_in[16]; p.ple_gate = (const float*)d_in[17]; p.ln2_g = (const float*)d_in[18];
    p.ln2_b = (const float*)d_in[19];
    p.out = (float*)d_out;
    unsigned char* ws = (unsigned char*)d_ws;
    const size_t MiB = 1024 * 1024;
    p.y1 = (float*)(ws + 0 * MiB);
    p.hb = (bf16_t*)(ws + 128 * MiB);
    p.hp = (bf16_t*)(ws + 128 * MiB);
    p.xb = (bf16_t*)(ws + 256 * MiB);
    p.mixb = (bf16_t*)(ws + 320 * MiB);
    p.rb = (bf16_t*)(ws + 320 * MiB);
    p.pb = (bf16_t*)(ws + 384 * MiB);
    p.u8 = (unsigned char*)(ws + 400 * MiB);
    p.v8 = (unsigned char*)(ws + 416 * MiB);
    p.sc2 = (bf16_t*)(ws + 432 * MiB);
    p.rope = (float*)(ws + 434 * MiB);
    p.stats = (float*)(ws + 436 * MiB);
    p.cb2 = (unsigned*)(ws + 438 * MiB);
    p.mext = (bf16_t*)(ws + 440 * MiB);
    p.yext = (bf16_t*)(ws + 442 * MiB);
    p.y1b = (bf16_t*)(ws + 0 * MiB);
    p.ids = (int*)(ws + 464 * MiB);
    p.gates = (float*)(ws + 480 * MiB);
    unsigned char* wb = ws + 496 * MiB;
    p.WinT = (bf16_t*)wb; wb += (size_t)INW * DM * 2;
    p.WoutT = (bf16_t*)wb; wb += (size_t)DM * DM * 2;
    p.WgT = (bf16_t*)wb; wb += (size_t)DM * DM * 2;
    p.WpT = (bf16_t*)wb; wb += (size_t)DM * 256 * 2;
    p.keysb = (bf16_t*)wb; wb += (size_t)16 * 128 * 128 * 2;
    p.Wqb = (bf16_t*)(ws + 240 * MiB);
    p.MT = (bf16_t*)(ws + 244 * MiB);
    p.bar = (unsigned*)(ws + 510 * MiB);
    p.wgb = (float*)(p.bar + XCD_BAR_WORDS + 640);

    static int grid_blocks = 0;
    if (!grid_blocks) {
        int dev = 0, cus = 0, per_cu = 0;
        (void)hipGetDevice(&dev);
        (void)hipDeviceGetAttribute(&cus, hipDeviceAttributeMultiprocessorCount, dev);
        (void)hipOccupancyMaxActiveBlocksPerMultiprocessor(&per_cu, mega, 256, 0);
        if (per_cu > 2) per_cu = 2;
        grid_blocks = cus * per_cu;
    }
    (void)hipMemsetAsync(p.bar, 0, (XCD_BAR_WORDS + 640 + 4096) * sizeof(unsigned), stream);
    void* args[] = {&p};
    hipError_t e = hipLaunchCooperativeKernel((void*)mega, dim3(grid_blocks), dim3(256), args, 0, stream);
    if (e != hipSuccess) fprintf(stderr, "cooperative launch failed: %s (grid %d)\n", hipGetErrorString(e), grid_blocks);
}
```

Baseline: 1.309 ms.

## Overlap weight prep with attention, use DPP/permlane reductions, vectorize epilogue stores

Moves the conversion of the PEER tables, the p input and the later-phase weights out of the prep phase into a ph_tables phase. Odd and even blocks run it before or after attention and conv, so it overlaps compute instead of sitting before a barrier. Replaces shuffle-based reductions with DPP and permlane swaps, uses the hardware bf16 pack instruction, and regroups GEMM epilogue stores into 16-byte writes via permlane16_swap. It also adds s_setprio around MFMA sections, pipelines the conv and KV tile loads, simplifies the barrier generation counter, and writes a bf16 intermediate y2b. Numeric and ordering changes (rounding mode, barrier gen semantics) carry correctness risk.

New measurement: 1.161 ms. 1.13x faster.

```diff
diff --git a/kernel.hip b/kernel.hip
--- a/kernel.hip
+++ b/kernel.hip
@@ -24,13 +24,28 @@
 __device__ __forceinline__ float bf2f(bf16_t b) { return __uint_as_float(((unsigned)b) << 16); }
 __device__ __forceinline__ float bflo(unsigned w) { return __uint_as_float(w << 16); }
 __device__ __forceinline__ float bfhi(unsigned w) { return __uint_as_float(w & 0xffff0000u); }
-__device__ __forceinline__ unsigned pack2(float a, float b) { return (unsigned)f2bf(a) | ((unsigned)f2bf(b) << 16); }
+__device__ __forceinline__ unsigned pack2(float a, float b) { unsigned r; asm("v_cvt_pk_bf16_f32 %0, %1, %2" : "=v"(r) : "v"(a), "v"(b)); return r; }
 
 __device__ __forceinline__ float sigmul(float x, float g) { return x * __builtin_amdgcn_rcpf(1.0f + __expf(-g)); }
+template <int CTRL> __device__ __forceinline__ float dppf(float v) {
+    return __int_as_float(__builtin_amdgcn_update_dpp(0, __float_as_int(v), CTRL, 0xF, 0xF, true));
+}
+#define DPP_ROR(n) (0x120 + (n))
+#define DPP_XOR1 0xB1
+#define DPP_XOR2 0x4E
+__device__ __forceinline__ float xrow16_sum(float v) { const auto r = __builtin_amdgcn_permlane16_swap(__float_as_uint(v), __float_as_uint(v), false, false); return __uint_as_float(r[0]) + __uint_as_float(r[1]); }
+__device__ __forceinline__ float xrow32_sum(float v) { const auto r = __builtin_amdgcn_permlane32_swap(__float_as_uint(v), __float_as_uint(v), false, false); return __uint_as_float(r[0]) + __uint_as_float(r[1]); }
+__device__ __forceinline__ float xrow16_max(float v) { const auto r = __builtin_amdgcn_permlane16_swap(__float_as_uint(v), __float_as_uint(v), false, false); return fmaxf(__uint_as_float(r[0]), __uint_as_float(r[1])); }
+__device__ __forceinline__ float xrow32_max(float v) { const auto r = __builtin_amdgcn_permlane32_swap(__float_as_uint(v), __float_as_uint(v), false, false); return fmaxf(__uint_as_float(r[0]), __uint_as_float(r[1])); }
+__device__ __forceinline__ int xhalf_i(int v, bool upper) { const auto r = __builtin_amdgcn_permlane32_swap((unsigned)v, (unsigned)v, false, false); return (int)(upper ? r[0] : r[1]); }
+__device__ __forceinline__ float xhalf_f(float v, bool upper) { return __int_as_float(xhalf_i(__float_as_int(v), upper)); }
 __device__ __forceinline__ float wave_sum(float v) {
-#pragma unroll
-    for (int o = 32; o >= 1; o >>= 1) v += __shfl_xor(v, o);
-    return v;
+    v += dppf<DPP_ROR(8)>(v); v += dppf<DPP_ROR(4)>(v); v += dppf<DPP_ROR(2)>(v); v += dppf<DPP_ROR(1)>(v);
+    return xrow32_sum(xrow16_sum(v));
+}
+__device__ __forceinline__ float wave_max(float v) {
+    v = fmaxf(v, dppf<DPP_ROR(8)>(v)); v = fmaxf(v, dppf<DPP_ROR(4)>(v)); v = fmaxf(v, dppf<DPP_ROR(2)>(v)); v = fmaxf(v, dppf<DPP_ROR(1)>(v));
+    return xrow32_max(xrow16_max(v));
 }
 
 struct Params {
@@ -40,7 +55,7 @@
     float* out;
     bf16_t *xb, *pb, *WinT, *WoutT, *WgT, *WpT, *keysb, *Wqb, *MT, *hb, *mixb, *rb;
     float *y1, *gates, *rope, *stats, *wgb;
-    bf16_t *y1b, *yext, *mext; unsigned* cb2;
+    bf16_t *y1b, *yext, *mext, *y2b; unsigned* cb2;
     bf16_t* sc2;
     bf16_t* hp;
     int *ids;
@@ -161,7 +176,7 @@
 #pragma unroll
                 for (int i = 0; i < 4; ++i) m = fmaxf(m, fabsf(v[q][k][i]));
 #pragma unroll
-            for (int o = 32; o >= 1; o >>= 1) m = fmaxf(m, __shfl_xor(m, o));
+            for (int o = 0; o < 1; ++o) m = wave_max(m);
             int ex = (m > 0.f) ? (8 - (int)((__float_as_uint(m) >> 23) & 0xffu) + 127 - ((__float_as_uint(m) & 0x7fffffu) > 0x600000u ? 1 : 0)) : 0;
             ex = min(max(ex, -100), 100);
             const float sc = __uint_as_float((unsigned)(127 + ex) << 23);
@@ -176,13 +191,22 @@
         }
     }
 }
+__device__ void ph_tables(const Params& p, unsigned char* smem) {
+    float* tile = (float*)smem;
+    __syncthreads();
+    cvt_table_fp8<true>(p, p.pu, p.u8, p.sc2, 16384);
+    cvt_table_fp8<false>(p, p.pv, p.v8, p.sc2 + 1, 16384);
+    cvt_rows(p.p, p.pb, (size_t)T_TOK * 256);
+    cvt_rows(p.keys, p.keysb, (size_t)16 * 128 * 128);
+    transpose_cvt(p.w_out, p.WoutT, DM, DM, tile);
+    cvt_wq_fold(p, smem);
+    transpose_cvt(p.ple_gate, p.WgT, DM, DM, tile);
+    transpose_cvt(p.ple_proj, p.WpT, 256, DM, tile);
+    __syncthreads();
+}
 __device__ void ph_prep(const Params& p, unsigned char* smem) {
     float* tile = (float*)smem;
     cvt_rows(p.x, p.xb, (size_t)T_TOK * DM);
-    cvt_rows(p.p, p.pb, (size_t)T_TOK * 256);
-    cvt_table_fp8<true>(p, p.pu, p.u8, p.sc2, 16384);
-    cvt_table_fp8<false>(p, p.pv, p.v8, p.sc2 + 1, 16384);
-    cvt_rows(p.keys, p.keysb, (size_t)16 * 128 * 128);
     for (int i = blockIdx.x * 256 + threadIdx.x; i < T_TOK * 8; i += gridDim.x * 256) {
         const int t = i >> 3, j = i & 7;
         const float inv = powf(500000.0f, -(float)j * 0.125f);
@@ -190,10 +214,6 @@
         p.rope[t * 16 + j] = cs; p.rope[t * 16 + 8 + j] = sn;
     }
     transpose_cvt<true>(p.w_in, p.WinT, DM, INW, tile);
-    transpose_cvt(p.w_out, p.WoutT, DM, DM, tile);
-    cvt_wq_fold(p, smem);
-    transpose_cvt(p.ple_gate, p.WgT, DM, DM, tile);
-    transpose_cvt(p.ple_proj, p.WpT, 256, DM, tile);
 }
 
 #define LDS_AS __attribute__((address_space(3)))
@@ -210,11 +230,12 @@
     const bf16_t* gA = A + (size_t)(wid * 32 + prow) * lda + pc * 8;
     const bf16_t* gB = Bt + (size_t)(wid * 32 + prow) * ldb + pc * 8;
     const size_t a8 = (size_t)8 * lda, b8 = (size_t)8 * ldb;
-#define GEMM_ISSUE(kt, st) do { \
-        _Pragma("unroll") for (int _i = 0; _i < 4; ++_i) { \
+#define GEMM_ISSUE(kt, st) do {   \
+        _Pragma("unroll") for (int _i = 0; _i < 4; ++_i) \
             __builtin_amdgcn_global_load_lds((const unsigned*)(gA + _i * a8 + (size_t)(kt) * 64), (LDS_AS unsigned*)(lds + (st) * GEMM_STAGE + (wid * 4 + _i) * 1024), 16, 0, 0); \
+        _Pragma("unroll") for (int _i = 0; _i < 4; ++_i) \
             __builtin_amdgcn_global_load_lds((const unsigned*)(gB + _i * b8 + (size_t)(kt) * 64), (LDS_AS unsigned*)(lds + (st) * GEMM_STAGE + 16384 + (wid * 4 + _i) * 1024), 16, 0, 0); \
-        } } while (0)
+        } while (0)
     const int swz0 = ((0 * 4 + fq) ^ (fr & 7)) * 16, swz1 = ((1 * 4 + fq) ^ (fr & 7)) * 16;
     const int aoff = (wr * 64 + fr) * 128, boff = 16384 + (wc * 64 + fr) * 128;
     if (!PRE) GEMM_ISSUE(0, 0);
@@ -234,6 +255,7 @@
                 __builtin_amdgcn_global_load_lds((const unsigned*)(qB + (size_t)(_i * 8) * nldb), (LDS_AS unsigned*)(lds + 16384 + (wid * 4 + _i) * 1024), 16, 0, 0);
             }
         }
+        __builtin_amdgcn_s_setprio(1);
         const LDS_AS unsigned char* sb = lds + st * GEMM_STAGE;
         bf16x8 af0[4], bf0[4], af1[4], bf1[4];
 #pragma unroll
@@ -258,6 +280,7 @@
 #pragma unroll
         for (int q = 0; q < 8; ++q) { __builtin_amdgcn_sched_group_barrier(0x008, 2, 0); __builtin_amdgcn_sched_group_barrier(0x100, 1, 0); }
         __builtin_amdgcn_sched_group_barrier(0x008, 16, 0);
+        __builtin_amdgcn_s_setprio(0);
         asm volatile("s_waitcnt lgkmcnt(0)" ::: "memory");
         __builtin_amdgcn_s_barrier();
         asm volatile("" ::: "memory");
@@ -292,6 +315,7 @@
         asm volatile("" ::: "memory");
         if (kt + 1 < nk) GW_ISSUE(kt + 1, st ^ 1);
         const LDS_AS unsigned char* sb = lds + st * GW_STAGE;
+        __builtin_amdgcn_s_setprio(1);
         bf16x8 af[4], bfr[8];
 #pragma unroll
         for (int mi = 0; mi < 4; ++mi) af[mi] = *(const LDS_AS bf16x8*)(sb + aoff + mi * 1024);
@@ -302,6 +326,7 @@
 #pragma unroll
             for (int mi = 0; mi < 4; ++mi)
                 acc[mi][ni] = __builtin_amdgcn_mfma_f32_16x16x32_bf16(bfr[ni], af[mi], acc[mi][ni], 0, 0, 0);
+        __builtin_amdgcn_s_setprio(0);
         asm volatile("s_waitcnt lgkmcnt(0)" ::: "memory");
         __builtin_amdgcn_s_barrier();
         asm volatile("" ::: "memory");
@@ -340,21 +365,24 @@
                    else          gemm128<false, false>(p.xb + (size_t)m0 * DM, DM, p.WinT + (size_t)n0 * DM, DM, DM, smem, acc); }
         pre = has_next;
         if (n0 >= 768) {
-            const int cb = ((n0 - 768) >> 7) * 64 + wc * 32 + fq * 4;
+            const int cb = ((n0 - 768) >> 7) * 64 + wc * 32 + (fq & 1) * 16 + (fq & 2) * 4;
 #pragma unroll
             for (int mi = 0; mi < 4; ++mi) {
                 const int row = m0 + wr * 64 + mi * 16 + fr;
+                uint2 o[2];
 #pragma unroll
                 for (int k2 = 0; k2 < 2; ++k2) {
                     const f32x4 a = acc[mi][2 * k2], gt = acc[mi][2 * k2 + 1];
-                    uint2 o; o.x = pack2(sigmul(a[0], gt[0]), sigmul(a[1], gt[1])); o.y = pack2(sigmul(a[2], gt[2]), sigmul(a[3], gt[3]));
-                    *(uint2*)(p.hb + (size_t)row * INW + 768 + cb + k2 * 16) = o;
+                    o[k2].x = pack2(sigmul(a[0], gt[0]), sigmul(a[1], gt[1])); o[k2].y = pack2(sigmul(a[2], gt[2]), sigmul(a[3], gt[3]));
                 }
+                const auto t0 = __builtin_amdgcn_permlane16_swap(o[0].x, o[1].x, false, false), t1 = __builtin_amdgcn_permlane16_swap(o[0].y, o[1].y, false, false);
+                *(u32x4*)(p.hb + (size_t)row * INW + 768 + cb) = (u32x4){t0[0], t1[0], t0[1], t1[1]};
             }
         } else {
 #pragma unroll
         for (int mi = 0; mi < 4; ++mi) {
             const int row = m0 + wr * 64 + mi * 16 + fr;
+            uint2 og[4];
 #pragma unroll
             for (int ni = 0; ni < 4; ++ni) {
                 const int col0 = n0 + wc * 64 + ni * 16;
@@ -363,12 +391,16 @@
                     const f32x4 cs = *(const f32x4*)(p.rope + (size_t)row * 16 + (fq & 1) * 4), sn = *(const f32x4*)(p.rope + (size_t)row * 16 + 8 + (fq & 1) * 4);
 #pragma unroll
                     for (int r = 0; r < 4; ++r) {
-                        const float other = __shfl_xor(v[r], 32);
+                        const float other = xhalf_f(v[r], fq >= 2);
                         v[r] = (fq < 2) ? (v[r] * cs[r] - other * sn[r]) : (v[r] * cs[r] + other * sn[r]);
                     }
                 }
-                uint2 o; o.x = pack2(v[0], v[1]); o.y = pack2(v[2], v[3]);
-                *(uint2*)(p.hb + (size_t)row * INW + col0 + fq * 4) = o;
+                og[ni].x = pack2(v[0], v[1]); og[ni].y = pack2(v[2], v[3]);
+            }
+#pragma unroll
+            for (int k = 0; k < 2; ++k) {
+                const auto t0 = __builtin_amdgcn_permlane16_swap(og[2 * k].x, og[2 * k + 1].x, false, false), t1 = __builtin_amdgcn_permlane16_swap(og[2 * k].y, og[2 * k + 1].y, false, false);
+                *(u32x4*)(p.hb + (size_t)row * INW + n0 + wc * 64 + k * 32 + (fq & 1) * 16 + (fq & 2) * 4) = (u32x4){t0[0], t1[0], t0[1], t1[1]};
             }
         }
         }
@@ -387,20 +419,28 @@
     for (int u = vb; u < 16 * 16 * 2; u += gridDim.x) {
         const int kvh = u & 1, nb = (u >> 1) & 15, b = u >> 5;
         __syncthreads();
-        for (int c = tid; c < 256 * 8; c += 256) {
-            const int li = c >> 3, kc = c & 7;
-            const int pos = nb * 128 - 128 + li;
-            u32x4 kv = {0u, 0u, 0u, 0u}, vv = {0u, 0u, 0u, 0u};
-            if (pos >= 0) {
-                const bf16_t* base = p.hb + (size_t)(b * SEQ + pos) * INW;
-                kv = *(const u32x4*)(base + 512 + kvh * 64 + kc * 8);
-                vv = *(const u32x4*)(base + 640 + kvh * 64 + kc * 8);
-            }
-            *(u32x4*)(sK + li * ASTR + kc * 8) = kv;
-#pragma unroll
-            for (int i = 0; i < 4; ++i) {
-                sVt[(kc * 8 + 2 * i) * VSTR + li] = (bf16_t)(vv[i] & 0xffffu);
-                sVt[(kc * 8 + 2 * i + 1) * VSTR + li] = (bf16_t)(vv[i] >> 16);
+        {
+            u32x4 kv[8], vv[8];
+#pragma unroll
+            for (int it = 0; it < 8; ++it) {
+                const int c = tid + it * 256, li = c >> 3, kc = c & 7;
+                const int pos = nb * 128 - 128 + li;
+                const bf16_t* base = p.hb + (size_t)(b * SEQ + (pos >= 0 ? pos : 0)) * INW;
+                kv[it] = *(const u32x4*)(base + 512 + kvh * 64 + kc * 8);
+                vv[it] = *(const u32x4*)(base + 640 + kvh * 64 + kc * 8);
+            }
+#pragma unroll
+            for (int it = 0; it < 8; ++it) {
+                const int c = tid + it * 256, li = c >> 3, kc = c & 7;
+                const bool ok = nb * 128 - 128 + li >= 0;
+                const u32x4 z = {0u, 0u, 0u, 0u};
+                const u32x4 kq = ok ? kv[it] : z, vq = ok ? vv[it] : z;
+                *(u32x4*)(sK + li * ASTR + kc * 8) = kq;
+#pragma unroll
+                for (int i = 0; i < 4; ++i) {
+                    sVt[(kc * 8 + 2 * i) * VSTR + li] = (bf16_t)(vq[i] & 0xffffu);
+                    sVt[(kc * 8 + 2 * i + 1) * VSTR + li] = (bf16_t)(vq[i] >> 16);
+                }
             }
         }
         __syncthreads();
@@ -434,28 +474,28 @@
                     S[j] = __builtin_amdgcn_mfma_f32_32x32x16_bf16(a, qf[ks], S[j], 0, 0, 0);
                 }
             }
-            float m2 = sink2;
+            float mr = -3.0e38f;
 #pragma unroll
             for (int j = 0; j < 5; ++j) {
                 const bool tile_ok = (nb > 0) || (qt + j >= 4);
 #pragma unroll
                 for (int r = 0; r < 16; ++r) {
-                    const int kl = (r & 3) + 8 * (r >> 2) + 4 * hh;
-                    bool ok = tile_ok;
-                    if (j == 0) ok = ok && (kl > r32);
-                    if (j == 4) ok = ok && (kl <= r32);
-                    const float t = ok ? S[j][r] * C1 : -1.0e30f;
-                    S[j][r] = t;
-                    m2 = fmaxf(m2, t);
+                    if (j == 0 || j == 4) {
+                        const int kl = (r & 3) + 8 * (r >> 2) + 4 * hh;
+                        const bool ok = tile_ok && (j == 0 ? (kl > r32) : (kl <= r32));
+                        S[j][r] = ok ? S[j][r] : -3.0e38f;
+                    } else if (!tile_ok) S[j][r] = -3.0e38f;
+                    mr = fmaxf(mr, S[j][r]);
                 }
             }
-            m2 = fmaxf(m2, __shfl_xor(m2, 32));
+            mr = xrow32_max(mr);
+            const float m2 = fmaxf(mr * C1, sink2);
             float l = 0.f;
 #pragma unroll
             for (int j = 0; j < 5; ++j)
 #pragma unroll
-                for (int r = 0; r < 16; ++r) { const float e = __builtin_amdgcn_exp2f(S[j][r] - m2); S[j][r] = e; l += e; }
-            l += __shfl_xor(l, 32);
+                for (int r = 0; r < 16; ++r) { const float e = __builtin_amdgcn_exp2f(fmaf(S[j][r], C1, -m2)); S[j][r] = e; l += e; }
+            l = xrow32_sum(l);
             l += __builtin_amdgcn_exp2f(sink2 - m2);
             f32x16 O[2];
 #pragma unroll
@@ -530,28 +570,48 @@
 #pragma unroll
             for (int jl = 0; jl < 16; ++jl) { a0[jl] = bias.x; a1[jl] = bias.y; }
             const bf16_t* gp = gl + (jh * 16) * 512 + 2 * tid;
-#pragma unroll
-            for (int il = 0; il < 46; ++il) {
-                const unsigned gw = *(const unsigned*)(gp + il * 512);
-                const float g0 = bflo(gw), g1 = bfhi(gw);
-#pragma unroll
-                for (int jl = 0; jl < 16; ++jl)
-                    if (il - jl >= 0 && il - jl <= 30) { a0[jl] += w0[il - jl] * g0; a1[jl] += w1[il - jl] * g1; }
-                if ((il & 3) == 3) __builtin_amdgcn_sched_barrier(0);
+            unsigned gq[2][4];
+#pragma unroll
+            for (int q = 0; q < 4; ++q) gq[0][q] = *(const unsigned*)(gp + q * 512);
+#pragma unroll
+            for (int g = 0; g < 12; ++g) {
+                if (g < 11) {
+#pragma unroll
+                    for (int q = 0; q < 4; ++q) { const int il = (g + 1) * 4 + q; if (il < 46) gq[(g + 1) & 1][q] = *(const unsigned*)(gp + il * 512); }
+                }
+                __builtin_amdgcn_sched_barrier(0);
+#pragma unroll
+                for (int q = 0; q < 4; ++q) {
+                    const int il = g * 4 + q;
+                    if (il < 46) {
+                        const unsigned gw = gq[g & 1][q];
+                        const float g0 = bflo(gw), g1 = bfhi(gw);
+#pragma unroll
+                        for (int jl = 0; jl < 16; ++jl)
+                            if (il - jl >= 0 && il - jl <= 30) { a0[jl] += w0[il - jl] * g0; a1[jl] += w1[il - jl] * g1; }
+                    }
+                }
+                __builtin_amdgcn_sched_barrier(0);
             }
             float v[32];
 #pragma unroll
             for (int jl = 0; jl < 16; ++jl) { v[jl] = a0[jl] + a1[jl]; v[16 + jl] = a0[jl] * a0[jl] + a1[jl] * a1[jl]; }
 #pragma unroll
-            for (int st = 16; st >= 1; st >>= 1) {
+            for (int i2 = 0; i2 < 16; ++i2) {
+                const auto r = __builtin_amdgcn_permlane16_swap(__float_as_uint(v[i2]), __float_as_uint(v[i2 + 16]), false, false);
+                v[i2] = __uint_as_float(r[0]) + __uint_as_float(r[1]);
+            }
+#pragma unroll
+            for (int st = 8; st >= 1; st >>= 1) {
                 const bool up = (lane & st) != 0;
 #pragma unroll
                 for (int i2 = 0; i2 < st; ++i2) {
                     const float keep = up ? v[i2 + st] : v[i2], send = up ? v[i2] : v[i2 + st];
-                    v[i2] = keep + __shfl_xor(send, st);
+                    const float got = st == 8 ? dppf<DPP_ROR(8)>(send) : (st == 2 ? dppf<DPP_XOR2>(send) : (st == 1 ? dppf<DPP_XOR1>(send) : dppf<0x1B>(dppf<0x141>(send))));
+                    v[i2] = keep + got;
                 }
             }
-            const float tot = v[0] + __shfl_xor(v[0], 32);
+            const float tot = xrow32_sum(v[0]);
             __syncthreads();
             if (lane < 32) red[wid * 32 + lane] = tot;
             __syncthreads();
@@ -574,9 +634,10 @@
     for (int t = vb; t < (T_TOK / 128) * ntn; t += gridDim.x) {
         const int m0 = (t / ntn) * 128, n0 = (t % ntn) * 256;
         f32x4 acc[4][8]; zero_accw(acc);
-        u32x2 xq[2][8];
+        u32x4 xq[2][4];
+        const int cpair = (fq & 1) * 16 + (fq & 2) * 4;
 #define GO_XLD(mi, buf) do { const int _row = m0 + wr * 64 + (mi) * 16 + fr; \
-            _Pragma("unroll") for (int _ni = 0; _ni < 8; ++_ni) xq[buf][_ni] = *(const u32x2*)(p.xb + (size_t)_row * DM + n0 + wc * 128 + _ni * 16 + fq * 4); } while (0)
+            _Pragma("unroll") for (int _k = 0; _k < 4; ++_k) xq[buf][_k] = *(const u32x4*)(p.xb + (size_t)_row * DM + n0 + wc * 128 + _k * 32 + cpair); } while (0)
         gemmW(p.mixb + (size_t)m0 * DM, DM, p.WoutT + (size_t)n0 * DM, DM, DM, smem, acc);
         GO_XLD(0, 0);
 #pragma unroll
@@ -585,16 +646,18 @@
             if (mi < 3) GO_XLD(mi + 1, (mi + 1) & 1);
             float sm = 0.f, sq = 0.f;
 #pragma unroll
-            for (int ni = 0; ni < 8; ++ni) {
-                const int col = n0 + wc * 128 + ni * 16 + fq * 4;
-                const u32x2 xw = xq[mi & 1][ni];
-                const f32x4 xv = {bflo(xw[0]), bfhi(xw[0]), bflo(xw[1]), bfhi(xw[1])};
-                const f32x4 y = xv * ALPHA + acc[mi][ni];
-                sm += (y[0] + y[1]) + (y[2] + y[3]); sq += (y[0] * y[0] + y[1] * y[1]) + (y[2] * y[2] + y[3] * y[3]);
-                u32x2 o; o[0] = pack2(y[0], y[1]); o[1] = pack2(y[2], y[3]);
-                *(u32x2*)(p.y1b + (size_t)row * DM + col) = o;
-            }
-            sm += __shfl_xor(sm, 16); sq += __shfl_xor(sq, 16); sm += __shfl_xor(sm, 32); sq += __shfl_xor(sq, 32);
+            for (int k = 0; k < 4; ++k) {
+                const u32x4 xl = xq[mi & 1][k];
+                const auto s0 = __builtin_amdgcn_permlane16_swap(xl[0], xl[2], false, false), s1 = __builtin_amdgcn_permlane16_swap(xl[1], xl[3], false, false);
+                const f32x4 xa = {bflo(s0[0]), bfhi(s0[0]), bflo(s1[0]), bfhi(s1[0])}, xb2 = {bflo(s0[1]), bfhi(s0[1]), bflo(s1[1]), bfhi(s1[1])};
+                const f32x4 ya = xa * ALPHA + acc[mi][2 * k], yb = xb2 * ALPHA + acc[mi][2 * k + 1];
+                sm += ((ya[0] + ya[1]) + (ya[2] + ya[3])) + ((yb[0] + yb[1]) + (yb[2] + yb[3]));
+                sq += ((ya[0] * ya[0] + ya[1] * ya[1]) + (ya[2] * ya[2] + ya[3] * ya[3])) + ((yb[0] * yb[0] + yb[1] * yb[1]) + (yb[2] * yb[2] + yb[3] * yb[3]));
+                const auto t0 = __builtin_amdgcn_permlane16_swap(pack2(ya[0], ya[1]), pack2(yb[0], yb[1]), false, false);
+                const auto t1 = __builtin_amdgcn_permlane16_swap(pack2(ya[2], ya[3]), pack2(yb[2], yb[3]), false, false);
+                *(u32x4*)(p.y1b + (size_t)row * DM + n0 + wc * 128 + k * 32 + cpair) = (u32x4){t0[0], t1[0], t0[1], t1[1]};
+            }
+            sm = xrow32_sum(xrow16_sum(sm)); sq = xrow32_sum(xrow16_sum(sq));
             if (fq == 0) *(f32x2*)(p.stats + (size_t)row * 16 + ((n0 >> 8) * 2 + wc) * 2) = (f32x2){sm, sq};
         }
     }
@@ -620,40 +683,59 @@
 }
 __device__ void ph_ln2(const Params& p, const int vb) {
     const int lane = threadIdx.x & 63, wid = threadIdx.x >> 6;
-    for (int r = vb * 4 + wid; r < T_TOK; r += gridDim.x * 4)
-        ln_row(p.out + (size_t)r * DM, p.ln2_g, p.ln2_b, p.out + (size_t)r * DM, (bf16_t*)nullptr, lane);
+    for (int r = vb * 4 + wid; r < T_TOK; r += gridDim.x * 4) {
+        const bf16_t* src = p.y2b + (size_t)r * DM;
+        f32x4 v[4]; float s = 0.f;
+#pragma unroll
+        for (int i = 0; i < 4; ++i) {
+            const u32x2 w = *(const u32x2*)(src + i * 256 + lane * 4);
+            v[i] = (f32x4){bflo(w[0]), bfhi(w[0]), bflo(w[1]), bfhi(w[1])};
+            s += (v[i][0] + v[i][1]) + (v[i][2] + v[i][3]);
+        }
+        const float mu = wave_sum(s) * (1.0f / 1024.0f);
+        float q = 0.f;
+#pragma unroll
+        for (int i = 0; i < 4; ++i) { const f32x4 d = v[i] - mu; q += (d[0] * d[0] + d[1] * d[1]) + (d[2] * d[2] + d[3] * d[3]); }
+        const float rstd = rsqrtf(wave_sum(q) * (1.0f / 1024.0f) + LN_EPS);
+        float* dst = p.out + (size_t)r * DM;
+#pragma unroll
+        for (int i = 0; i < 4; ++i) {
+            const f32x4 gg = *(const f32x4*)(p.ln2_g + i * 256 + lane * 4), bb = *(const f32x4*)(p.ln2_b + i * 256 + lane * 4);
+            __builtin_nontemporal_store((v[i] - mu) * rstd * gg + bb, (f32x4*)(dst + i * 256 + lane * 4));
+        }
+    }
 }
 
 #define QSTR 136
-__device__ __forceinline__ int f2key(float f) { const int b = __float_as_int(f); return b ^ ((b >> 31) & 0x7fffffff); }
-__device__ __forceinline__ float key2f(int k) { return __int_as_float(k ^ ((k >> 31) & 0x7fffffff)); }
+__device__ __forceinline__ int f2key(float f) { return __float_as_int(f); }
+__device__ __forceinline__ float key2f(int k) { return __int_as_float(k); }
+__device__ __forceinline__ int kmax(int a, int b) { return __float_as_int(fmaxf(__int_as_float(a), __int_as_float(b))); }
+__device__ __forceinline__ int kmin(int a, int b) { return __float_as_int(fminf(__int_as_float(a), __int_as_float(b))); }
+#define KPAD ((int)0xFF800000)
+#define S16_CE(i, j) { const int _hi = kmax(a[i], a[j]), _lo = kmin(a[i], a[j]); a[i] = _hi; a[j] = _lo; }
 __device__ __forceinline__ void sort16_desc(int (&a)[16]) {
-#pragma unroll
-    for (int lk = 1; lk <= 4; ++lk) {
-#pragma unroll
-        for (int lj = lk - 1; lj >= 0; --lj) {
-            const int k = 1 << lk, j = 1 << lj;
-#pragma unroll
-            for (int i = 0; i < 16; ++i) {
-                const int l = i ^ j;
-                if (l > i) {
-                    const int hi = max(a[i], a[l]), lo = min(a[i], a[l]);
-                    if ((i & k) == 0) { a[i] = hi; a[l] = lo; } else { a[i] = lo; a[l] = hi; }
-                }
-            }
-        }
-    }
-}
+    S16_CE(0, 13) S16_CE(1, 12) S16_CE(2, 15) S16_CE(3, 14) S16_CE(4, 8) S16_CE(5, 6) S16_CE(7, 11) S16_CE(9, 10)
+    S16_CE(0, 5) S16_CE(1, 7) S16_CE(2, 9) S16_CE(3, 4) S16_CE(6, 13) S16_CE(8, 14) S16_CE(10, 15) S16_CE(11, 12)
+    S16_CE(0, 1) S16_CE(2, 3) S16_CE(4, 5) S16_CE(6, 8) S16_CE(7, 9) S16_CE(10, 11) S16_CE(12, 13) S16_CE(14, 15)
+    S16_CE(0, 2) S16_CE(1, 3) S16_CE(4, 10) S16_CE(5, 11) S16_CE(6, 7) S16_CE(8, 9) S16_CE(12, 14) S16_CE(13, 15)
+    S16_CE(1, 2) S16_CE(3, 12) S16_CE(4, 6) S16_CE(5, 7) S16_CE(8, 10) S16_CE(9, 11) S16_CE(13, 14)
+    S16_CE(1, 4) S16_CE(2, 6) S16_CE(5, 8) S16_CE(7, 10) S16_CE(9, 13) S16_CE(11, 14)
+    S16_CE(2, 4) S16_CE(3, 6) S16_CE(9, 12) S16_CE(11, 13)
+    S16_CE(3, 5) S16_CE(6, 8) S16_CE(7, 9) S16_CE(10, 12)
+    S16_CE(3, 4) S16_CE(5, 6) S16_CE(7, 8) S16_CE(9, 10) S16_CE(11, 12)
+    S16_CE(6, 7) S16_CE(8, 9)
+}
+#undef S16_CE
 __device__ __forceinline__ void merge_top16(int (&a)[16], const int (&b)[16]) {
 #pragma unroll
-    for (int i = 0; i < 16; ++i) a[i] = max(a[i], b[15 - i]);
+    for (int i = 0; i < 16; ++i) a[i] = kmax(a[i], b[15 - i]);
 #pragma unroll
     for (int lj = 3; lj >= 0; --lj) {
         const int j = 1 << lj;
 #pragma unroll
         for (int i = 0; i < 16; ++i) {
             const int l = i ^ j;
-            if (l > i) { const int hi = max(a[i], a[l]), lo = min(a[i], a[l]); a[i] = hi; a[l] = lo; }
+            if (l > i) { const int hi = kmax(a[i], a[l]), lo = kmin(a[i], a[l]); a[i] = hi; a[l] = lo; }
         }
     }
 }
@@ -663,18 +745,18 @@
 }
 
 __device__ void ph_mprep(const Params& p, unsigned char* smem, const int vb) {
-    if (vb < 8) {
-        const int n = vb * 256 + threadIdx.x, hp = n >> 7;
-        const float* kr = p.keys + (size_t)n * 128;
-        float a = 0.f, b = 0.f;
-        for (int c4 = 0; c4 < 128; c4 += 4) {
-            const f32x4 kv = *(const f32x4*)(kr + c4), wg = *(const f32x4*)(p.wgb + hp * 128 + c4), wb = *(const f32x4*)(p.wgb + 2048 + hp * 128 + c4);
-            a += (kv[0] * wg[0] + kv[1] * wg[1]) + (kv[2] * wg[2] + kv[3] * wg[3]);
-            b += (kv[0] * wb[0] + kv[1] * wb[1]) + (kv[2] * wb[2] + kv[3] * wb[3]);
-        }
-        u32x4 c0 = {pack2(a, b), 0u, 0u, 0u}; const u32x4 z4 = {0u, 0u, 0u, 0u};
-        u32x4* me = (u32x4*)(p.mext + (size_t)n * 32);
-        me[0] = c0; me[1] = z4; me[2] = z4; me[3] = z4;
+    {
+        const int ln = threadIdx.x & 63, wv = threadIdx.x >> 6;
+        for (int n = vb * 4 + wv; n < 2048; n += gridDim.x * 4) {
+            const int hp = n >> 7;
+            const f32x2 kv = *(const f32x2*)(p.keys + (size_t)n * 128 + 2 * ln);
+            const f32x2 wg = *(const f32x2*)(p.wgb + hp * 128 + 2 * ln), wb = *(const f32x2*)(p.wgb + 2048 + hp * 128 + 2 * ln);
+            const float a = wave_sum(kv.x * wg.x + kv.y * wg.y), b = wave_sum(kv.x * wb.x + kv.y * wb.y);
+            if (ln < 4) {
+                const u32x4 c0 = {pack2(a, b), 0u, 0u, 0u}; const u32x4 z4 = {0u, 0u, 0u, 0u};
+                *((u32x4*)(p.mext + (size_t)n * 32) + ln) = ln == 0 ? c0 : z4;
+            }
+        }
     }
     const int tid = threadIdx.x, lane = tid & 63, wid = tid >> 6, wr = wid >> 1, wc = wid & 1, fr = lane & 15, fq = lane >> 4;
     for (int t = vb; t < 16 * 8; t += gridDim.x) {
@@ -703,7 +785,7 @@
     top16_of_64(v);
     int o[16];
 #pragma unroll
-    for (int i = 0; i < 16; ++i) o[i] = __shfl_xor(v[0][i], 32);
+    for (int i = 0; i < 16; ++i) o[i] = xhalf_i(v[0][i], hh != 0);
     merge_top16(v[0], o);
 #pragma unroll
     for (int i = 0; i < 16; ++i) K[i] = v[0][i];
@@ -747,6 +829,7 @@
             RH_ISSUE_AT(qA, r16, qB, r16, st ^ 1);
         }
         const LDS_AS unsigned char* sb = lds + st * GW_STAGE;
+        __builtin_amdgcn_s_setprio(1);
 #pragma unroll
         for (int k16 = 0; k16 < 2; ++k16) {
             const int sw = ((k16 * 2 + hh) ^ fx) * 16;
@@ -757,6 +840,7 @@
                 S[mt] = __builtin_amdgcn_mfma_f32_32x32x16_bf16(a, b, S[mt], 0, 0, 0);
             }
         }
+        __builtin_amdgcn_s_setprio(0);
         asm volatile("s_waitcnt lgkmcnt(0)" ::: "memory");
         __builtin_amdgcn_s_barrier();
         asm volatile("" ::: "memory");
@@ -801,22 +885,53 @@
         pre = has_next;
 #pragma unroll
         for (int i = 0; i < 16; ++i) KL[r32 * 33 + hh * 16 + i] = K0[i] ^ ((K0[i] ^ K1[i]) & hmask);
-        float s1[16], s2[16];
-#pragma unroll
-        for (int i = 0; i < 16; ++i) { s1[i] = key2f(K0[i] & ~0x7F); s2[i] = key2f(K1[i] & ~0x7F); }
-        int c[4][16];
-#pragma unroll
-        for (int i = 0; i < 16; ++i)
-#pragma unroll
-            for (int j = 0; j < 16; ++j)
-                if ((i + 1) * (j + 1) <= 16) {
-                    constexpr int OFFS[16] = {0, 16, 24, 29, 33, 36, 38, 40, 42, 43, 44, 45, 46, 47, 48, 49};
-                    const int q = OFFS[i] + j;
-                    c[q >> 4][q & 15] = (f2key(s1[i] + s2[j]) & ~0xFF) | (255 - (i * 16 + j));
-                }
-#pragma unroll
-        for (int qq = 50; qq < 64; ++qq) c[qq >> 4][qq & 15] = (int)0x80000000;
-        top16_of_64(c);
+        float sa[16], sb[16];
+#pragma unroll
+        for (int i = 0; i < 16; ++i) {
+            const int d = (K0[i] ^ K1[i]) & hmask;
+            sa[i] = key2f((K0[i] ^ d) & ~0x7F); sb[i] = key2f((K1[i] ^ d) & ~0x7F);
+        }
+        int c[2][16];
+        { const int k_ = (f2key(sa[0] + sb[0]) & ~0xFF) | 255; c[0][0] = k_ ^ ((k_ ^ KPAD) & hmask); }
+        c[0][1] = (f2key(sa[0] + sb[1]) & ~0xFF) | (254 ^ (17 & hmask));
+        c[0][2] = (f2key(sa[0] + sb[2]) & ~0xFF) | (253 ^ (34 & hmask));
+        c[0][3] = (f2key(sa[0] + sb[3]) & ~0xFF) | (252 ^ (51 & hmask));
+        c[0][4] = (f2key(sa[0] + sb[4]) & ~0xFF) | (251 ^ (68 & hmask));
+        c[0][5] = (f2key(sa[0] + sb[5]) & ~0xFF) | (250 ^ (85 & hmask));
+        c[0][6] = (f2key(sa[0] + sb[6]) & ~0xFF) | (249 ^ (102 & hmask));
+        c[0][7] = (f2key(sa[0] + sb[7]) & ~0xFF) | (248 ^ (119 & hmask));
+        c[0][8] = (f2key(sa[0] + sb[8]) & ~0xFF) | (247 ^ (136 & hmask));
+        c[0][9] = (f2key(sa[0] + sb[9]) & ~0xFF) | (246 ^ (153 & hmask));
+        c[0][10] = (f2key(sa[0] + sb[10]) & ~0xFF) | (245 ^ (170 & hmask));
+        c[0][11] = (f2key(sa[0] + sb[11]) & ~0xFF) | (244 ^ (187 & hmask));
+        c[0][12] = (f2key(sa[0] + sb[12]) & ~0xFF) | (243 ^ (204 & hmask));
+        c[0][13] = (f2key(sa[0] + sb[13]) & ~0xFF) | (242 ^ (221 & hmask));
+        c[0][14] = (f2key(sa[0] + sb[14]) & ~0xFF) | (241 ^ (238 & hmask));
+        c[0][15] = (f2key(sa[0] + sb[15]) & ~0xFF) | (240 ^ (255 & hmask));
+        { const int k_ = (f2key(sa[1] + sb[1]) & ~0xFF) | 238; c[1][0] = k_ ^ ((k_ ^ KPAD) & hmask); }
+        c[1][1] = (f2key(sa[1] + sb[2]) & ~0xFF) | (237 ^ (51 & hmask));
+        c[1][2] = (f2key(sa[1] + sb[3]) & ~0xFF) | (236 ^ (34 & hmask));
+        c[1][3] = (f2key(sa[1] + sb[4]) & ~0xFF) | (235 ^ (85 & hmask));
+        c[1][4] = (f2key(sa[1] + sb[5]) & ~0xFF) | (234 ^ (68 & hmask));
+        c[1][5] = (f2key(sa[1] + sb[6]) & ~0xFF) | (233 ^ (119 & hmask));
+        c[1][6] = (f2key(sa[1] + sb[7]) & ~0xFF) | (232 ^ (102 & hmask));
+        { const int k_ = (f2key(sa[2] + sb[2]) & ~0xFF) | 221; c[1][7] = k_ ^ ((k_ ^ KPAD) & hmask); }
+        c[1][8] = (f2key(sa[2] + sb[3]) & ~0xFF) | (220 ^ (17 & hmask));
+        c[1][9] = (f2key(sa[2] + sb[4]) & ~0xFF) | (219 ^ (102 & hmask));
+        { const int k_ = (f2key(sa[3] + sb[3]) & ~0xFF) | 204; c[1][10] = k_ ^ ((k_ ^ KPAD) & hmask); }
+        c[1][11] = KPAD;
+        c[1][12] = KPAD;
+        c[1][13] = KPAD;
+        c[1][14] = KPAD;
+        c[1][15] = KPAD;
+        sort16_desc(c[0]); sort16_desc(c[1]);
+        merge_top16(c[0], c[1]);
+        {
+            int o[16];
+#pragma unroll
+            for (int i = 0; i < 16; ++i) o[i] = xhalf_i(c[0][i], hh != 0);
+            merge_top16(c[0], o);
+        }
         const float mx = key2f(c[0][0] & ~0xFF);
         float e[16]; float den = 0.f;
 #pragma unroll
@@ -850,8 +965,8 @@
     if (ntok <= 0) return;
     LDS_AS unsigned char* wb = (LDS_AS unsigned char*)smem + wid * 18432;
     LDS_AS unsigned char* ring = wb + 16384;
-    const unsigned char* ubase = p.u8 + (size_t)s * (16384 * 128) + ((c ^ q) * 16);
-    const unsigned char* ubase1 = p.u8 + (size_t)s * (16384 * 128) + ((c ^ q ^ 1) * 16);
+    const unsigned char* ubs = p.u8 + (size_t)__builtin_amdgcn_readfirstlane(s) * (16384 * 128);
+    const unsigned ulo = (c ^ q) * 16, ulo1 = (c ^ q ^ 1) * 16;
     const unsigned char* rsrc; unsigned rstr;
     if (lane < 32) { rsrc = (const unsigned char*)p.ids + lane * 16; rstr = 512; }
     else if (lane < 48) { rsrc = (const unsigned char*)p.y1b + s * 256 + (lane - 32) * 16; rstr = 2048; }
@@ -862,7 +977,7 @@
         const u32x4 _a0 = _q[0], _a1 = _q[1], _b0 = _q[16], _b1 = _q[17]; \
         ia[0] = _a0[0]; ia[1] = _a0[1]; ia[2] = _a0[2]; ia[3] = _a0[3]; ia[4] = _a1[0]; ia[5] = _a1[1]; ia[6] = _a1[2]; ia[7] = _a1[3]; \
         ib[0] = _b0[0]; ib[1] = _b0[1]; ib[2] = _b0[2]; ib[3] = _b0[3]; ib[4] = _b1[0]; ib[5] = _b1[1]; ib[6] = _b1[2]; ib[7] = _b1[3]; } while (0)
-#define PM_DMA(i, id) __builtin_amdgcn_global_load_lds((const unsigned*)((((i) & 1) ? ubase1 : ubase) + (size_t)(id) * 128), (LDS_AS unsigned*)(wb + (i) * 1024), 16, 0, 0)
+#define PM_DMA(i, id) __builtin_amdgcn_global_load_lds((const unsigned*)(ubs + (unsigned)(((id) << 7) + (((i) & 1) ? ulo1 : ulo))), (LDS_AS unsigned*)(wb + (i) * 1024), 16, 0, 0)
     const int key = (j & 7) ^ (j >> 3);
     const LDS_AS unsigned char* brd = wb + j * 128 + (((2 * kb) ^ key) * 16);
     const int bx1 = (key & 1) ? -16 : 16;
@@ -902,13 +1017,13 @@
         f32x4 acc[8];
         asm volatile("s_waitcnt vmcnt(16)" ::: "memory");
         unsigned ia[8], ib[8]; PM_IDS(n + 1, ia, ib);
-        asm volatile("s_waitcnt lgkmcnt(0)" ::: "memory");
         PM_RING(n + 2);
         u32x4 bq[2][2]; unsigned xwn; float ssqn; u32x4 xn0, xn1; float iscn;
         asm volatile("s_waitcnt vmcnt(15)" ::: "memory");
         bq[0][0] = *(const LDS_AS u32x4*)(brd); bq[0][1] = *(const LDS_AS u32x4*)(brd + bx1);
 #pragma unroll
         for (int m = 0; m < 8; ++m) {
+            __builtin_amdgcn_s_setprio(2);
             if (m < 7) {
                 asm volatile("s_waitcnt vmcnt(13)" ::: "memory");
                 bq[(m + 1) & 1][0] = *(const LDS_AS u32x4*)(brd + (m + 1) * 2048); bq[(m + 1) & 1][1] = *(const LDS_AS u32x4*)(brd + (m + 1) * 2048 + bx1);
@@ -917,6 +1032,7 @@
                 asm volatile("s_waitcnt lgkmcnt(0)" ::: "memory");
             }
             PM_DMA(2 * m, ia[m]); PM_DMA(2 * m + 1, ib[m]);
+            __builtin_amdgcn_s_setprio(0);
             const u32x4 b0 = bq[m & 1][0], b1 = bq[m & 1][1];
             f32x4 a = {0.f, 0.f, 0.f, 0.f};
             a = __builtin_amdgcn_mfma_f32_16x16x32_fp8_fp8(xa[0], (i64)(((unsigned long long)b0[1] << 32) | b0[0]), a, 0, 0, 0);
@@ -942,7 +1058,13 @@
     unsigned* lsc = (unsigned*)smem;
     LDS_AS unsigned char* img = (LDS_AS unsigned char*)smem + 65536 + wid * 256;
     __syncthreads();
-    for (int i = threadIdx.x; i < 16384 / 4; i += 256) *(u32x4*)(lsc + 4 * i) = *(const u32x4*)((const unsigned*)p.sc2 + 4 * i);
+    {
+        const int wv = __builtin_amdgcn_readfirstlane(threadIdx.x >> 6);
+#pragma unroll
+        for (int i = 0; i < 16; ++i)
+            __builtin_amdgcn_global_load_lds((const unsigned*)((const unsigned char*)p.sc2 + (wv * 16 + i) * 1024 + lane * 16), (LDS_AS unsigned*)((LDS_AS unsigned char*)smem + (wv * 16 + i) * 1024), 16, 0, 0);
+        asm volatile("s_waitcnt vmcnt(0)" ::: "memory");
+    }
     __syncthreads();
     const int e0 = 2 * lane, e1 = e0 + 1;
     const int ix0 = (e0 & 3) * 32 + ((e0 >> 2) & 3) * 8 + (e0 >> 4), ix1 = (e1 & 3) * 32 + ((e1 >> 2) & 3) * 8 + (e1 >> 4);
@@ -951,7 +1073,8 @@
 #pragma unroll
         for (int s = 0; s < 8; ++s) { const unsigned w = *(const unsigned*)(p.hp + ((size_t)t * 8 + s) * 128 + 2 * lane); h += (f32x2){bflo(w), bfhi(w)}; }
         f32x2 pq = *(const f32x2*)(p.stats + (size_t)t * 16 + (lane & 7) * 2);
-        pq.x += __shfl_xor(pq.x, 1); pq.y += __shfl_xor(pq.y, 1); pq.x += __shfl_xor(pq.x, 2); pq.y += __shfl_xor(pq.y, 2); pq.x += __shfl_xor(pq.x, 4); pq.y += __shfl_xor(pq.y, 4);
+        pq.x += dppf<DPP_ROR(4)>(pq.x); pq.y += dppf<DPP_ROR(4)>(pq.y); pq.x += dppf<DPP_ROR(2)>(pq.x); pq.y += dppf<DPP_ROR(2)>(pq.y);
+        pq.x += dppf<DPP_ROR(1)>(pq.x); pq.y += dppf<DPP_ROR(1)>(pq.y);
         const float mu = pq.x * (1.0f / 1024.0f), rstd = rsqrtf(fmaxf(pq.y * (1.0f / 1024.0f) - mu * mu, 0.f) + LN_EPS);
         int2 id = *(const int2*)(p.ids + (size_t)t * 128 + 2 * lane);
         id.x &= 0x3fff; id.y &= 0x3fff;
@@ -962,8 +1085,7 @@
         a.x = gelu_gate(rstd * (h.x * bflo(s0) - mu * bflo(c0)) + bfhi(c0), gt.x) * bfhi(s0);
         a.y = gelu_gate(rstd * (h.y * bflo(s1) - mu * bflo(c1)) + bfhi(c1), gt.y) * bfhi(s1);
         float am = fmaxf(fabsf(a.x), fabsf(a.y));
-#pragma unroll
-        for (int o = 32; o >= 1; o >>= 1) am = fmaxf(am, __shfl_xor(am, o));
+        am = wave_max(am);
         int be = (int)(__float_as_uint(am) >> 23); be = be < 20 ? 20 : (be > 240 ? 240 : be);
         const float sc = __uint_as_float((unsigned)(261 - be) << 23);
         const unsigned iscb = (unsigned)(be - 7) << 23;
@@ -991,8 +1113,8 @@
     if (ntok <= 0) return;
     LDS_AS unsigned char* wb = (LDS_AS unsigned char*)smem + wid * 18432;
     LDS_AS unsigned char* ring = wb + 16384;
-    const unsigned char* vbase = p.v8 + (size_t)s * (16384 * 128) + ((c ^ q) * 16);
-    const unsigned char* vbase1 = p.v8 + (size_t)s * (16384 * 128) + ((c ^ q ^ 1) * 16);
+    const unsigned char* vbs = p.v8 + (size_t)__builtin_amdgcn_readfirstlane(s) * (16384 * 128);
+    const unsigned vlo = (c ^ q) * 16, vlo1 = (c ^ q ^ 1) * 16;
     const unsigned char* rsrc; unsigned rstr;
     if (lane < 32) { rsrc = (const unsigned char*)p.ids + lane * 16; rstr = 512; }
     else if (lane < 48) { rsrc = (const unsigned char*)p.gates + (lane - 32) * 16; rstr = 512; }
@@ -1000,7 +1122,7 @@
 #define PV_RING(n) __builtin_amdgcn_global_load_lds((const unsigned*)(rsrc + (size_t)PM_TOK(n) * rstr), (LDS_AS unsigned*)(ring + ((n) & 1) * 1024), 16, 0, 0)
 #define PV_IDS(n, idv) do { const LDS_AS u32x4* _q = (const LDS_AS u32x4*)(ring + ((n) & 1) * 1024 + q * 64); \
         _Pragma("unroll") for (int _k = 0; _k < 4; ++_k) { const u32x4 _v = _q[_k]; idv[4 * _k] = _v[0] & 0x3fffu; idv[4 * _k + 1] = _v[1] & 0x3fffu; idv[4 * _k + 2] = _v[2] & 0x3fffu; idv[4 * _k + 3] = _v[3] & 0x3fffu; } } while (0)
-#define PV_DMA(i, id) __builtin_amdgcn_global_load_lds((const unsigned*)((((i) & 1) ? vbase1 : vbase) + (size_t)(id) * 128), (LDS_AS unsigned*)(wb + (i) * 1024), 16, 0, 0)
+#define PV_DMA(i, id) __builtin_amdgcn_global_load_lds((const unsigned*)(vbs + (unsigned)(((id) << 7) + (((i) & 1) ? vlo1 : vlo))), (LDS_AS unsigned*)(wb + (i) * 1024), 16, 0, 0)
     const int key = (j >> 1) ^ (kb & 1);
     const LDS_AS unsigned char* tb = wb + (8 * kb + (j >> 1)) * 128 + (j & 1) * 8;
     const LDS_AS unsigned char* ard = ring + 512 + (j & 1) * 128 + kb * 32;
@@ -1032,7 +1154,6 @@
         for (int ct = 0; ct < 8; ++ct) acc[ct] = (f32x4){0.f, 0.f, 0.f, 0.f};
         asm volatile("s_waitcnt vmcnt(16)" ::: "memory");
         unsigned idv[16]; PV_IDS(n + 1, idv);
-        asm volatile("s_waitcnt lgkmcnt(0)" ::: "memory");
         PV_RING(n + 2);
         v2i32 bv[2][8];
         asm volatile("s_waitcnt vmcnt(13)" ::: "memory");
@@ -1040,6 +1161,7 @@
         for (int ct = 0; ct < 8; ++ct) bv[0][ct] = __builtin_amdgcn_ds_read_tr8_b64_v2i32((LDS_AS v2i32*)(tb + ((ct ^ key) << 4)));
 #pragma unroll
         for (int ks = 0; ks < 4; ++ks) {
+            __builtin_amdgcn_s_setprio(2);
             if (ks < 3) {
                 asm volatile("s_waitcnt vmcnt(9)" ::: "memory");
 #pragma unroll
@@ -1050,6 +1172,7 @@
             }
 #pragma unroll
             for (int i = 0; i < 4; ++i) PV_DMA(4 * ks + i, idv[4 * ks + i]);
+            __builtin_amdgcn_s_setprio(0);
 #pragma unroll
             for (int ct = 0; ct < 8; ++ct)
                 acc[ct] = __builtin_amdgcn_mfma_f32_16x16x32_fp8_fp8(xa[ks], (i64)(((unsigned long long)(unsigned)bv[ks & 1][ct][1] << 32) | (unsigned)bv[ks & 1][ct][0]), acc[ct], 0, 0, 0);
@@ -1063,7 +1186,7 @@
             vc = kb == 0 ? w1 : (kb == 1 ? w3 : (kb == 2 ? w5 : w7));
         }
         const bool od = (j & 1) != 0;
-        const float got = __shfl_xor(od ? va : vc, 1);
+        const float got = dppf<DPP_XOR1>(od ? va : vc);
         const float p0 = (od ? got : va) * isc, p1 = (od ? vc : got) * isc;
         const float r0 = ALPHA * ((bflo(yw) - mu) * rs * g2.x + b2.x) + p0, r1 = ALPHA * ((bfhi(yw) - mu) * rs * g2.y + b2.y) + p1;
         *(unsigned*)(p.rb + (size_t)t * DM + d0) = pack2(r0, r1);
@@ -1093,13 +1216,20 @@
         for (int mi = 0; mi < 4; ++mi) {
             const int row = m0 + wr * 64 + mi * 16 + fr;
 #pragma unroll
-            for (int ni = 0; ni < 4; ++ni) {
-                const int col = n0 + wc * 64 + ni * 16 + fq * 4;
-                const u32x2 rw = *(const u32x2*)(p.rb + (size_t)row * DM + col);
-                f32x4 rv = {bflo(rw[0]), bfhi(rw[0]), bflo(rw[1]), bfhi(rw[1])};
-#pragma unroll
-                for (int r = 0; r < 4; ++r) rv[r] += sigmul(acc2[mi][ni][r], acc[mi][ni][r]);
-                *(f32x4*)(p.out + (size_t)row * DM + col) = rv;
+            for (int k = 0; k < 2; ++k) {
+                const u32x4 rl = *(const u32x4*)(p.rb + (size_t)row * DM + n0 + wc * 64 + k * 32 + (fq & 1) * 16 + (fq & 2) * 4);
+                const auto s0 = __builtin_amdgcn_permlane16_swap(rl[0], rl[2], false, false), s1 = __builtin_amdgcn_permlane16_swap(rl[1], rl[3], false, false);
+                unsigned pk[2][2];
+#pragma unroll
+                for (int h = 0; h < 2; ++h) {
+                    const int ni = 2 * k + h;
+                    f32x4 rv = {bflo(s0[h]), bfhi(s0[h]), bflo(s1[h]), bfhi(s1[h])};
+#pragma unroll
+                    for (int r = 0; r < 4; ++r) rv[r] += sigmul(acc2[mi][ni][r], acc[mi][ni][r]);
+                    pk[h][0] = pack2(rv[0], rv[1]); pk[h][1] = pack2(rv[2], rv[3]);
+                }
+                const auto t0 = __builtin_amdgcn_permlane16_swap(pk[0][0], pk[1][0], false, false), t1 = __builtin_amdgcn_permlane16_swap(pk[0][1], pk[1][1], false, false);
+                *(u32x4*)(p.y2b + (size_t)row * DM + n0 + wc * 64 + k * 32 + (fq & 1) * 16 + (fq & 2) * 4) = (u32x4){t0[0], t1[0], t0[1], t1[1]};
             }
         }
     }
@@ -1159,10 +1289,9 @@
             if (og + 1u == (tg + 1u) * nx) xb_add(&bar[XB_TOPGEN], 1u);
             else XB_SPIN(xb_ld(&bar[XB_TOPGEN]) == tg, bar);
             __builtin_amdgcn_fence(__ATOMIC_ACQUIRE, "agent");
-            xb_add(&bar[XB_XGEN(b.x)], 1u);
             asm volatile("s_waitcnt vmcnt(0)" ::: "memory");
         } else {
-            XB_SPIN(xb_ld(&bar[XB_XGEN(b.x)]) == gen, bar);
+            XB_SPIN(xb_ld(&bar[XB_TOPGEN]) == gen, bar);
             __builtin_amdgcn_fence(__ATOMIC_ACQUIRE, "agent");
             asm volatile("s_waitcnt vmcnt(0)" ::: "memory");
         }
@@ -1181,8 +1310,9 @@
     ph_prep(p, smem);            xcd_barrier(gb);
     const int vb = (int)st[2];
     ph_gemm_in(p, smem, vb);     xcd_barrier(gb);
-    ph_attn(p, smem, vb);
-    ph_conv(p, smem, vb);        xcd_barrier(gb);
+    if (vb & 1) { ph_tables(p, smem); ph_attn(p, smem, vb); ph_conv(p, smem, vb); }
+    else        { ph_attn(p, smem, vb); ph_conv(p, smem, vb); ph_tables(p, smem); }
+    xcd_barrier(gb);
     ph_mprep(p, smem, vb);
     ph_gemm_out(p, smem, vb);    xcd_barrier(gb);
     ph_route(p, smem, vb);       xcd_barrier(gb);
@@ -1206,6 +1336,7 @@
     unsigned char* ws = (unsigned char*)d_ws;
     const size_t MiB = 1024 * 1024;
     p.y1 = (float*)(ws + 0 * MiB);
+    p.y2b = (bf16_t*)(ws + 64 * MiB);
     p.hb = (bf16_t*)(ws + 128 * MiB);
     p.hp = (bf16_t*)(ws + 128 * MiB);
     p.xb = (bf16_t*)(ws + 256 * MiB);
```
